# Optimization experiments

Measured on AMD Instinct MI355X. Metric: run time of the kernel, lower is better.

Reference implementation:

```python
"""Hybrid decoder layer: sandwich-normalised parallel token mixers (Griffin RG-LRU branch + sliding-window GQA with attention sinks) merged by per-channel sigmoid gates, followed by a sandwich-normalised squared-ReLU MLP.

Inputs:  x (BATCH, SEQ, D_MODEL) float32, positions (BATCH, SEQ) int32, per-layer weights stacked on a leading DEPTH axis.
Output:  (BATCH, SEQ, D_MODEL).
"""
import jax, jax.numpy as jnp
from jax import lax
import numpy as np

D_MODEL = 2048
BATCH = 4
SEQ = 8192
DEPTH = 1

D_RNN = 2048
N_RNN_BLOCKS = 8
RNN_BLOCK = D_RNN // N_RNN_BLOCKS
CONV_WIDTH = 4
LRU_C = 8.0
N_Q_HEADS = 32
N_KV_HEADS = 4
HEAD_DIM = 64
Q_GROUP = N_Q_HEADS // N_KV_HEADS
WINDOW = 128
ATTN_BLOCK = 128
ROPE_THETA = 10000.0
D_FF = 4 * D_MODEL
RMS_EPS = 1e-6
NEG_INF = -1e30

IN_SPLITS = (D_RNN, D_RNN, N_Q_HEADS * HEAD_DIM, N_KV_HEADS * HEAD_DIM, N_KV_HEADS * HEAD_DIM, D_MODEL, D_MODEL)
IN_OFFSETS = tuple(int(o) for o in np.cumsum(IN_SPLITS)[:-1])
D_IN = int(sum(IN_SPLITS))


def rmsnorm(x, g):
    xf = x.astype(jnp.float32)
    y = xf * lax.rsqrt(jnp.mean(xf * xf, axis=-1, keepdims=True) + RMS_EPS)
    return (y * g.astype(jnp.float32)).astype(x.dtype)


def rope(x, positions):
    half = HEAD_DIM // 2
    inv_freq = ROPE_THETA ** (-jnp.arange(0, HEAD_DIM, 2, dtype=jnp.float32) / HEAD_DIM)
    ang = positions.astype(jnp.float32)[..., None] * inv_freq
    cos = jnp.cos(ang)[:, :, None, :]
    sin = jnp.sin(ang)[:, :, None, :]
    xf = x.astype(jnp.float32)
    x1, x2 = xf[..., :half], xf[..., half:]
    out = jnp.concatenate([x1 * cos - x2 * sin, x2 * cos + x1 * sin], axis=-1)
    return out.astype(x.dtype)


def causal_depthwise_conv(x, w, b):
    S = x.shape[1]
    xp = jnp.pad(x, ((0, 0), (CONV_WIDTH - 1, 0), (0, 0)))
    y = b
    for k in range(CONV_WIDTH):
        y = y + xp[:, k:k + S] * w[k]
    return y


def rg_lru(x, positions, w_a, b_a, w_x, b_x, lam):
    B, S, _ = x.shape
    xf = x.astype(jnp.float32)
    xb = xf.reshape(B, S, N_RNN_BLOCKS, RNN_BLOCK)
    r = jax.nn.sigmoid(jnp.einsum('bsni,nij->bsnj', xb, w_a.astype(jnp.float32)).reshape(B, S, D_RNN) + b_a)
    i = jax.nn.sigmoid(jnp.einsum('bsni,nij->bsnj', xb, w_x.astype(jnp.float32)).reshape(B, S, D_RNN) + b_x)
    log_a = -LRU_C * r * jax.nn.softplus(-lam.astype(jnp.float32))
    a = jnp.exp(log_a)
    mult = jnp.sqrt(-jnp.expm1(2.0 * log_a))
    reset = (positions == 0)[..., None]
    a = jnp.where(reset, 0.0, a)
    mult = jnp.where(reset, 1.0, mult)
    b = mult * (i * xf)

    def combine(left, right):
        a_l, b_l = left
        a_r, b_r = right
        return a_l * a_r, a_r * b_l + b_r

    _, h = lax.associative_scan(combine, (a, b), axis=1)
    return h.astype(x.dtype)


def sliding_window_sink_attention(q, k, v, sinks):
    B, S = q.shape[0], q.shape[1]
    T = ATTN_BLOCK
    NB = S // T
    scale = HEAD_DIM ** -0.5
    qb = q.reshape(B, NB, T, N_KV_HEADS, Q_GROUP, HEAD_DIM) * scale
    kb = k.reshape(B, NB, T, N_KV_HEADS, HEAD_DIM)
    vb = v.reshape(B, NB, T, N_KV_HEADS, HEAD_DIM)
    pad = ((0, 0), (1, 0), (0, 0), (0, 0), (0, 0))
    kk = jnp.concatenate([jnp.pad(kb, pad)[:, :-1], kb], axis=2)
    vv = jnp.concatenate([jnp.pad(vb, pad)[:, :-1], vb], axis=2)
    scores = jnp.einsum('bnqhgd,bnkhd->bnhgqk', qb, kk).astype(jnp.float32)
    qi = jnp.arange(T)[:, None]
    ki = jnp.arange(2 * T)[None, :]
    dist = qi + T - ki
    band = (dist >= 0) & (dist < WINDOW)
    not_pad = (jnp.arange(NB)[:, None, None] > 0) | (ki >= T)[None]
    valid = (band[None] & not_pad)[None, :, None, None]
    scores = jnp.where(valid, scores, NEG_INF)
    sink = sinks.astype(jnp.float32).reshape(N_KV_HEADS, Q_GROUP)[None, None, :, :, None, None]
    m = jnp.maximum(jnp.max(scores, axis=-1, keepdims=True), sink)
    p = jnp.exp(scores - m)
    denom = jnp.sum(p, axis=-1, keepdims=True) + jnp.exp(sink - m)
    probs = (p / denom).astype(v.dtype)
    out = jnp.einsum('bnhgqk,bnkhd->bnqhgd', probs, vv)
    return out.reshape(B, S, N_Q_HEADS * HEAD_DIM)


def setup_inputs(seed: int = 0) -> dict:
    key = jax.random.key(seed)
    ks = jax.random.split(key, 20)
    f32 = jnp.float32
    L = DEPTH

    def nrm(k, shape, scale):
        return jax.random.normal(k, shape, f32) * scale

    def gain(k):
        return 1.0 + 0.05 * jax.random.normal(k, (L, D_MODEL), f32)

    x = jax.random.normal(ks[0], (BATCH, SEQ, D_MODEL), f32)
    positions = jnp.broadcast_to(jnp.arange(SEQ, dtype=jnp.int32)[None, :], (BATCH, SEQ))
    u = jax.random.uniform(ks[9], (L, D_RNN), f32, 0.9, 0.999)
    a0 = u ** (1.0 / LRU_C)
    lru_lambda = jnp.log(a0) - jnp.log1p(-a0)
    return {
        "x": x,
        "positions": positions,
        "norm_mix_pre": gain(ks[1]),
        "w_in": nrm(ks[2], (L, D_MODEL, D_IN), D_MODEL ** -0.5),
        "conv_w": nrm(ks[3], (L, CONV_WIDTH, D_RNN), CONV_WIDTH ** -0.5),
        "conv_b": nrm(ks[4], (L, D_RNN), 0.01),
        "w_rg_a": nrm(ks[5], (L, N_RNN_BLOCKS, RNN_BLOCK, RNN_BLOCK), RNN_BLOCK ** -0.5),
        "b_rg_a": nrm(ks[6], (L, D_RNN), 0.01),
        "w_rg_x": nrm(ks[7], (L, N_RNN_BLOCKS, RNN_BLOCK, RNN_BLOCK), RNN_BLOCK ** -0.5),
        "b_rg_x": nrm(ks[8], (L, D_RNN), 0.01),
        "lru_lambda": lru_lambda,
        "attn_sinks": nrm(ks[10], (L, N_Q_HEADS), 0.5),
        "w_rnn_proj": nrm(ks[11], (L, D_RNN, D_MODEL), D_RNN ** -0.5),
        "w_attn_proj": nrm(ks[12], (L, N_Q_HEADS * HEAD_DIM, D_MODEL), (N_Q_HEADS * HEAD_DIM) ** -0.5),
        "w_out": nrm(ks[13], (L, D_MODEL, D_MODEL), D_MODEL ** -0.5),
        "norm_mix_post": gain(ks[14]),
        "norm_mlp_pre": gain(ks[15]),
        "w_mlp_up": nrm(ks[16], (L, D_MODEL, D_FF), D_MODEL ** -0.5),
        "w_mlp_down": nrm(ks[17], (L, D_FF, D_MODEL), D_FF ** -0.5),
        "norm_mlp_post": gain(ks[18]),
    }


def reference(x, positions, norm_mix_pre, w_in, conv_w, conv_b, w_rg_a, b_rg_a, w_rg_x, b_rg_x, lru_lambda, attn_sinks, w_rnn_proj, w_attn_proj, w_out, norm_mix_post, norm_mlp_pre, w_mlp_up, w_mlp_down, norm_mlp_post):
    B, S, _ = x.shape
    for l in range(DEPTH):
        h = rmsnorm(x, norm_mix_pre[l])
        proj = h @ w_in[l]
        xr, yr, q, k, v, g_rnn, g_attn = jnp.split(proj, IN_OFFSETS, axis=-1)
        xr = causal_depthwise_conv(xr, conv_w[l], conv_b[l])
        xr = rg_lru(xr, positions, w_rg_a[l], b_rg_a[l], w_rg_x[l], b_rg_x[l], lru_lambda[l])
        y_rnn = xr * jax.nn.gelu(yr)
        q = rope(q.reshape(B, S, N_Q_HEADS, HEAD_DIM), positions)
        k = rope(k.reshape(B, S, N_KV_HEADS, HEAD_DIM), positions)
        v = v.reshape(B, S, N_KV_HEADS, HEAD_DIM)
        y_att = sliding_window_sink_attention(q, k, v, attn_sinks[l])
        mix = jax.nn.sigmoid(g_rnn) * (y_rnn @ w_rnn_proj[l]) + jax.nn.sigmoid(g_attn) * (y_att @ w_attn_proj[l])
        x = x + rmsnorm(mix @ w_out[l], norm_mix_post[l])
        h = rmsnorm(x, norm_mlp_pre[l])
        u = jnp.square(jax.nn.relu(h @ w_mlp_up[l]))
        x = x + rmsnorm(u @ w_mlp_down[l], norm_mlp_post[l])
    return x
```

## Files before the change

### kernel.hip

```cpp
#include <hip/hip_runtime.h>
#include <hip/hip_cooperative_groups.h>
#include <cstdio>
#include <cstdint>
namespace cg = cooperative_groups;

#define LAS __attribute__((address_space(3)))
typedef unsigned short bf16_t;
typedef short bf16x8 __attribute__((ext_vector_type(8)));
typedef short s16x4 __attribute__((ext_vector_type(4)));
typedef float f32x4 __attribute__((ext_vector_type(4)));
typedef float f32x2 __attribute__((ext_vector_type(2)));
typedef float f32x16 __attribute__((ext_vector_type(16)));
typedef unsigned u32x4 __attribute__((ext_vector_type(4)));
typedef unsigned u32x2 __attribute__((ext_vector_type(2)));

constexpr int D_MODEL = 2048, BATCH = 4, SEQ = 8192, M_TOK = BATCH * SEQ;
constexpr int D_RNN = 2048, D_FF = 8192, D_IN = 10752;
constexpr int OFF_XR = 0, OFF_YR = 2048, OFF_Q = 4096, OFF_K = 6144, OFF_V = 6400, OFF_GR = 6656, OFF_GA = 8704;
constexpr float RMS_EPS = 1e-6f;
constexpr float LOG2E = 1.4426950408889634f;

constexpr size_t MiB = 1u << 20;
constexpr size_t WS_COS = 0, WS_SIN = 4 * MiB, WS_SUMA = 8 * MiB, WS_SUMB = 10 * MiB, WS_HIN = 12 * MiB;
constexpr size_t WS_WRGA = 14 * MiB, WS_WRGX = 15 * MiB, WS_WIN = 16 * MiB, WS_WRNN = 58 * MiB, WS_WATT = 66 * MiB, WS_WOUT = 74 * MiB;
constexpr size_t WS_WUP = 82 * MiB, WS_WDN = 114 * MiB, WS_P = 146 * MiB, WS_H = 818 * MiB, WS_U = 146 * MiB, WS_D = 658 * MiB, WS_CTL = 946 * MiB, WS_END = 947 * MiB;

constexpr int LDS_BYTES = 147456;
#ifndef REP_G
#define REP_G 1
#endif
#ifndef REP_A
#define REP_A 1
#endif
#ifndef REP_B
#define REP_B 1
#endif
#ifndef REP_C
#define REP_C 1
#endif

typedef __bf16 bf16x2_t __attribute__((ext_vector_type(2)));
__device__ __forceinline__ unsigned cvt_pk_bf16(float lo, float hi) { const f32x2 v = {lo, hi}; const bf16x2_t b = __builtin_convertvector(v, bf16x2_t); return __builtin_bit_cast(unsigned, b); }
__device__ __forceinline__ float bf2f(unsigned short b) { return __uint_as_float(((unsigned)b) << 16); }
__device__ __forceinline__ float bflo(unsigned w) { return __uint_as_float(w << 16); }
__device__ __forceinline__ float bfhi(unsigned w) { return __uint_as_float(w & 0xffff0000u); }
__device__ __forceinline__ float sigmoidf_(float v) { return __builtin_amdgcn_rcpf(1.0f + __builtin_amdgcn_exp2f(-v * LOG2E)); }
__device__ __forceinline__ float gelu_tanh(float v) { const float u = 1.5957691216057308f * (v + 0.044715f * v * v * v); return v * sigmoidf_(u); }
__device__ __forceinline__ float wave_sum(float v) {
#pragma unroll
    for (int o = 1; o < 64; o <<= 1) v += __shfl_xor(v, o);
    return v;
}

namespace pg8 {
constexpr int BM = 256, BK = 64, HALF = 128, HTB = HALF * BK * 2, STAGE_BYTES = 8 * HTB, NXCD = 8, WGM = 8;
__host__ __device__ __forceinline__ int lds_byte(int r, int c) { const int st = (r >> 4) * 2 + (c >> 5), rr = r & 15, cc = c & 31, ob = rr * 64 + cc * 2; return st * 1024 + (ob ^ (((ob >> 9) & 1) << 5)); }
__host__ __device__ __forceinline__ void stage_rc(int b, int& R, int& C) { const int st = b / 1024, sb = b % 1024, swz = sb ^ (((sb >> 9) & 1) << 5); R = (st >> 1) * 16 + swz / 64; C = (st & 1) * 32 + (swz % 64) / 2; }
__host__ __device__ __forceinline__ int perm32(int rho) { const int n = rho >> 4, i = rho & 15; return 8 * (i >> 2) + 4 * n + (i & 3); }

struct Unit { int pm, pn; };
struct Gemm { const bf16_t* A; const bf16_t* Bt; int M, N, K, lda; };

struct StaticOrder {
    int nM, nN, nwg, G, c;
    __device__ void init(int M, int N, int G_, int c_) { nM = M / BM; nN = N / BM; nwg = nM * nN; G = G_; c = c_; }
    __device__ bool next(int i, Unit& u) const {
        const long L = (long)i * G + c; if (L >= nwg) return false;
        int wgid = (int)L; { const int q = nwg / NXCD, r = nwg % NXCD, xcd = wgid % NXCD, off = wgid / NXCD; wgid = (xcd < r ? xcd * (q + 1) : r * (q + 1) + (xcd - r) * q) + off; }
        const int nig = WGM * nN, gid = wgid / nig, fm = gid * WGM, gsz = (nM - fm) < WGM ? (nM - fm) : WGM;
        u.pm = fm + ((wgid % nig) % gsz); u.pn = (wgid % nig) / gsz; return true;
    }
};

struct EpiBf16 {
    static constexpr bool PERM = true;
    bf16_t* O; int ldc; int mode;
    template <int ACT> __device__ __forceinline__ void run(const f32x4 (&acc)[2][2][4][2], const Unit& u, int wr, int wc, int fr, int fq) const {
        const int row0 = u.pm * BM + wr * 64 + fr, col0 = u.pn * BM + wc * 32 + 8 * fq;
#pragma unroll
        for (int ai = 0; ai < 2; ++ai)
#pragma unroll
            for (int m = 0; m < 4; ++m) { bf16_t* rowp = O + (size_t)(row0 + ai * HALF + m * 16) * ldc + col0;
#pragma unroll
                for (int bj = 0; bj < 2; ++bj) { f32x4 v0 = acc[ai][bj][m][0], v1 = acc[ai][bj][m][1];
#pragma unroll
                    for (int e = 0; e < 4; ++e) {
                        if (ACT == 1) { v0[e] = gelu_tanh(v0[e]); v1[e] = gelu_tanh(v1[e]); }
                        if (ACT == 2) { v0[e] = sigmoidf_(v0[e]); v1[e] = sigmoidf_(v1[e]); }
                        if (ACT == 3) { const float a0 = fmaxf(v0[e], 0.f), a1 = fmaxf(v1[e], 0.f); v0[e] = a0 * a0; v1[e] = a1 * a1; }
                    }
                    u32x4 w; w.x = cvt_pk_bf16(v0[0], v0[1]); w.y = cvt_pk_bf16(v0[2], v0[3]); w.z = cvt_pk_bf16(v1[0], v1[1]); w.w = cvt_pk_bf16(v1[2], v1[3]);
                    *(u32x4*)(rowp + bj * HALF) = w; } }
    }
    __device__ __forceinline__ void operator()(const f32x4 (&acc)[2][2][4][2], const Unit& u, int wr, int wc, int fr, int fq) const {
        if (mode == 3) { run<3>(acc, u, wr, wc, fr, fq); return; }
        if (mode == 4) { run<0>(acc, u, wr, wc, fr, fq); return; }
        const int seg = u.pn;
        if (seg >= 8 && seg < 16) run<1>(acc, u, wr, wc, fr, fq);
        else if (seg >= 26) run<2>(acc, u, wr, wc, fr, fq);
        else run<0>(acc, u, wr, wc, fr, fq);
    }
};
struct EpiGate {
    static constexpr bool PERM = true;
    bf16_t* G; const bf16_t* P; int ld;
    __device__ __forceinline__ void operator()(const f32x4 (&acc)[2][2][4][2], const Unit& u, int wr, int wc, int fr, int fq) const {
        const int row0 = u.pm * BM + wr * 64 + fr, col0 = u.pn * BM + wc * 32 + 8 * fq;
#pragma unroll
        for (int ai = 0; ai < 2; ++ai)
#pragma unroll
            for (int m = 0; m < 4; ++m) { const size_t ro = (size_t)(row0 + ai * HALF + m * 16) * ld + col0;
#pragma unroll
                for (int bj = 0; bj < 2; ++bj) { const f32x4 v0 = acc[ai][bj][m][0], v1 = acc[ai][bj][m][1];
                    const u32x4 g = *(const u32x4*)(G + ro + bj * HALF);
                    float o[8];
                    o[0] = bflo(g.x) * v0[0]; o[1] = bfhi(g.x) * v0[1]; o[2] = bflo(g.y) * v0[2]; o[3] = bfhi(g.y) * v0[3];
                    o[4] = bflo(g.z) * v1[0]; o[5] = bfhi(g.z) * v1[1]; o[6] = bflo(g.w) * v1[2]; o[7] = bfhi(g.w) * v1[3];
                    if (P) { const u32x4 p = *(const u32x4*)(P + ro + bj * HALF);
                        o[0] += bflo(p.x); o[1] += bfhi(p.x); o[2] += bflo(p.y); o[3] += bfhi(p.y); o[4] += bflo(p.z); o[5] += bfhi(p.z); o[6] += bflo(p.w); o[7] += bfhi(p.w); }
                    u32x4 w; w.x = cvt_pk_bf16(o[0], o[1]); w.y = cvt_pk_bf16(o[2], o[3]); w.z = cvt_pk_bf16(o[4], o[5]); w.w = cvt_pk_bf16(o[6], o[7]);
                    *(u32x4*)(G + ro + bj * HALF) = w; } }
    }
};
struct EpiF32 {
    static constexpr bool PERM = false;
    float* O; int ldc;
    __device__ __forceinline__ void operator()(const f32x4 (&acc)[2][2][4][2], const Unit& u, int wr, int wc, int fr, int fq) const {
        const int row0 = u.pm * BM + wr * 64 + fr, col0 = u.pn * BM + wc * 32 + 4 * fq;
#pragma unroll
        for (int ai = 0; ai < 2; ++ai)
#pragma unroll
            for (int m = 0; m < 4; ++m) { float* rowp = O + (size_t)(row0 + ai * HALF + m * 16) * ldc + col0;
#pragma unroll
                for (int bj = 0; bj < 2; ++bj)
#pragma unroll
                    for (int n = 0; n < 2; ++n) *(f32x4*)(rowp + bj * HALF + n * 16) = acc[ai][bj][m][n]; }
    }
};

template <class Epi>
__device__ __forceinline__ void gemm_phase(LAS unsigned char* lds, const Gemm g, const StaticOrder& S, const Epi& E) {
    int tid_ = threadIdx.x; asm volatile("" : "+v"(tid_));
    const int tid = tid_, wid = __builtin_amdgcn_readfirstlane(tid >> 6), lane = tid & 63, wr = wid >> 2, wc = wid & 3, fr = lane & 15, fq = lane >> 4;
    const int K = g.K, nt = K / BK, lda = g.lda;
    unsigned voffA[2], voffB[2];
#pragma unroll
    for (int i = 0; i < 2; ++i) { int R, C; stage_rc(tid * 16 + i * 8192, R, C); const int Rb = Epi::PERM ? ((R & ~31) + perm32(R & 31)) : R;
        voffA[i] = (unsigned)(R * lda + C) * 2u; voffB[i] = (unsigned)(Rb * K + C) * 2u; }
    const size_t kstep = (size_t)(BK * 2);
    const size_t hstepA = (size_t)HALF * lda * 2, hstepB = (size_t)HALF * K * 2;
    const size_t tstepA = 2 * hstepA, tstepB = 2 * hstepB;
    const unsigned ldsw = (unsigned)wid * 1024u;
    const int aoff = lds_byte(wr * 64 + fr, fq * 8), boff = lds_byte(wc * 32 + fr, fq * 8);
#define PG8_SA(b, h) (((b) * 2 + (h)) * HTB)
#define PG8_SB(b, h) ((4 + (b) * 2 + (h)) * HTB)
#define PG8_STAGE(bufoff, gbase, voff) do { _Pragma("unroll") for (int _i = 0; _i < 2; ++_i) \
        __builtin_amdgcn_global_load_lds((const unsigned*)((const char*)(gbase) + (voff)[_i]), (LAS unsigned*)(lds + (bufoff) + ldsw + _i * 8192), 16, 0, 0); } while (0)
#define PG8_LDA(dst, b, h) do { _Pragma("unroll") for (int m = 0; m < 4; ++m) _Pragma("unroll") for (int k = 0; k < 2; ++k) dst[m][k] = *(const LAS bf16x8*)(lds + PG8_SA(b, h) + aoff + m * 2048 + k * 1024); } while (0)
#define PG8_LDB(dst, b, h) do { _Pragma("unroll") for (int n = 0; n < 2; ++n) _Pragma("unroll") for (int k = 0; k < 2; ++k) dst[n][k] = *(const LAS bf16x8*)(lds + PG8_SB(b, h) + boff + n * 2048 + k * 1024); } while (0)
#define PG8_MMA(ai, bj, At, Bt) do { __builtin_amdgcn_s_setprio(1); _Pragma("unroll") for (int m = 0; m < 4; ++m) _Pragma("unroll") for (int n = 0; n < 2; ++n) _Pragma("unroll") for (int k = 0; k < 2; ++k) \
        acc[ai][bj][m][n] = __builtin_amdgcn_mfma_f32_16x16x32_bf16(Bt[n][k], At[m][k], acc[ai][bj][m][n], 0, 0, 0); __builtin_amdgcn_s_setprio(0); } while (0)
#define PG8_WAIT_V(n) asm volatile("s_waitcnt vmcnt(" #n ")" ::: "memory")
#define PG8_WAIT_L(n) asm volatile("s_waitcnt lgkmcnt(" #n ")" ::: "memory")
#define PG8_BAR __builtin_amdgcn_s_barrier()
#define PG8_SCHED __builtin_amdgcn_sched_barrier(0)
    Unit cur, nxt; int ui = 0;
    if (!S.next(0, cur)) return;
    f32x4 acc[2][2][4][2];
#pragma unroll
    for (int a = 0; a < 2; ++a)
#pragma unroll
        for (int b = 0; b < 2; ++b)
#pragma unroll
            for (int m = 0; m < 4; ++m)
#pragma unroll
                for (int n = 0; n < 2; ++n) acc[a][b][m][n] = (f32x4){0.f, 0.f, 0.f, 0.f};
    bf16x8 At[4][2], B0[2][2], B1[2][2];
    const char* cA = (const char*)g.A + (size_t)cur.pm * tstepA; const char* cB = (const char*)g.Bt + (size_t)cur.pn * tstepB;
    PG8_STAGE(PG8_SB(0, 0), cB, voffB); PG8_STAGE(PG8_SB(0, 1), cB + hstepB, voffB); PG8_STAGE(PG8_SA(0, 0), cA, voffA); PG8_STAGE(PG8_SA(0, 1), cA + hstepA, voffA);
    if (wr == 1) PG8_BAR;
    PG8_WAIT_V(2); PG8_BAR;
    PG8_STAGE(PG8_SB(1, 0), cB + kstep, voffB); PG8_STAGE(PG8_SA(1, 0), cA + kstep, voffA); PG8_STAGE(PG8_SB(1, 1), cB + hstepB + kstep, voffB);
    PG8_WAIT_V(6); PG8_BAR;
    for (;;) {
        const bool has_next = S.next(ui + 1, nxt);
        const char* nA = has_next ? (const char*)g.A + (size_t)nxt.pm * tstepA : cA; const char* nB = has_next ? (const char*)g.Bt + (size_t)nxt.pn * tstepB : cB;
        for (int t = 0; t < nt; t += 2) {
            const bool last = (t == nt - 2);
            const char* a1 = cA + (size_t)(t + 1) * kstep;
            const char* a2 = last ? nA : cA + (size_t)(t + 2) * kstep; const char* b2 = last ? nB : cB + (size_t)(t + 2) * kstep;
            const char* a3 = a2 + kstep; const char* b3 = b2 + kstep;
            PG8_LDB(B0, 0, 0); PG8_LDB(B1, 0, 1); PG8_SCHED; PG8_LDA(At, 0, 0); PG8_STAGE(PG8_SA(1, 1), a1 + hstepA, voffA);
            PG8_WAIT_V(8); PG8_WAIT_L(0); PG8_BAR; PG8_MMA(0, 0, At, B0); PG8_MMA(0, 1, At, B1); PG8_BAR; PG8_SCHED;
            PG8_LDA(At, 0, 1); PG8_STAGE(PG8_SB(0, 0), b2, voffB); PG8_STAGE(PG8_SB(0, 1), b2 + hstepB, voffB); PG8_STAGE(PG8_SA(0, 0), a2, voffA);
            PG8_WAIT_V(8); PG8_WAIT_L(0); PG8_BAR; PG8_MMA(1, 0, At, B0); PG8_MMA(1, 1, At, B1); PG8_BAR; PG8_SCHED;
            PG8_LDB(B0, 1, 0); PG8_LDB(B1, 1, 1); PG8_SCHED; PG8_LDA(At, 1, 0); PG8_STAGE(PG8_SA(0, 1), a2 + hstepA, voffA);
            PG8_WAIT_V(8); PG8_WAIT_L(0); PG8_BAR; PG8_MMA(0, 0, At, B0); PG8_MMA(0, 1, At, B1); PG8_BAR; PG8_SCHED;
            PG8_LDA(At, 1, 1); PG8_STAGE(PG8_SB(1, 0), b3, voffB); PG8_STAGE(PG8_SB(1, 1), b3 + hstepB, voffB); PG8_STAGE(PG8_SA(1, 0), a3, voffA);
            PG8_WAIT_V(8); PG8_WAIT_L(0); PG8_BAR; PG8_MMA(1, 0, At, B0); PG8_MMA(1, 1, At, B1); PG8_BAR; PG8_SCHED;
        }
        if (wr == 0) PG8_BAR;
        E(acc, cur, wr, wc, fr, fq);
        if (!has_next) break;
#pragma unroll
        for (int a = 0; a < 2; ++a)
#pragma unroll
            for (int b = 0; b < 2; ++b)
#pragma unroll
                for (int m = 0; m < 4; ++m)
#pragma unroll
                    for (int n = 0; n < 2; ++n) acc[a][b][m][n] = (f32x4){0.f, 0.f, 0.f, 0.f};
        cur = nxt; cA = nA; cB = nB; ++ui;
        if (wr == 1) PG8_BAR;
    }
    PG8_WAIT_V(0);
    PG8_BAR;
#undef PG8_SA
#undef PG8_SB
#undef PG8_STAGE
#undef PG8_LDA
#undef PG8_LDB
#undef PG8_MMA
#undef PG8_WAIT_V
#undef PG8_WAIT_L
#undef PG8_BAR
#undef PG8_SCHED
}
}

struct Args {
    const float* x; const int* pos; const float* g_pre; const float* w_in; const float* conv_w; const float* conv_b;
    const float* w_rg_a; const float* b_rg_a; const float* w_rg_x; const float* b_rg_x; const float* lam; const float* sinks;
    const float* w_rnn; const float* w_attn; const float* w_out; const float* g_post; const float* g_mlp_pre;
    const float* w_up; const float* w_down; const float* g_mlp_post;
    float* out; unsigned char* ws;
};

__device__ __forceinline__ void p0_transpose_item(const float* W, int K, int N, bf16_t* WT, LAS float* scr, int item, int lane) {
    const int nblk = N / 32, kb = item / nblk, nb = item % nblk, k0 = 64 * kb, n0 = 32 * nb;
    float tv[32];
#pragma unroll
    for (int i = 0; i < 32; ++i) tv[i] = W[(size_t)(k0 + 2 * i + (lane >> 5)) * N + n0 + (lane & 31)];
#pragma unroll
    for (int i = 0; i < 32; ++i) scr[(2 * i + (lane >> 5)) * 33 + (lane & 31)] = tv[i];
    asm volatile("s_waitcnt lgkmcnt(0)" ::: "memory");
    const int c = lane & 7;
#pragma unroll
    for (int j = 0; j < 4; ++j) { const int n = (lane >> 3) + 8 * j; const LAS float* s = scr + (8 * c) * 33 + n;
        u32x4 o; o.x = cvt_pk_bf16(s[0 * 33], s[1 * 33]); o.y = cvt_pk_bf16(s[2 * 33], s[3 * 33]); o.z = cvt_pk_bf16(s[4 * 33], s[5 * 33]); o.w = cvt_pk_bf16(s[6 * 33], s[7 * 33]);
        *(u32x4*)(WT + (size_t)(n0 + n) * K + k0 + 8 * c) = o; }
    asm volatile("s_waitcnt lgkmcnt(0)" ::: "memory");
}

__device__ __forceinline__ void rms_row_to_bf16(const float* xrow, const float* g, bf16_t* orow, int lane) {
    const f32x4* xr = (const f32x4*)xrow + lane; const f32x4* gr = (const f32x4*)g + lane;
    f32x4 v[8]; float s = 0.f;
#pragma unroll
    for (int j = 0; j < 8; ++j) { v[j] = xr[64 * j]; s += (v[j].x * v[j].x + v[j].y * v[j].y) + (v[j].z * v[j].z + v[j].w * v[j].w); }
    const float rstd = 1.0f / sqrtf(wave_sum(s) * (1.f / D_MODEL) + RMS_EPS);
    u32x2* o8 = (u32x2*)orow + lane;
#pragma unroll
    for (int j = 0; j < 8; ++j) { const f32x4 gg = gr[64 * j]; u32x2 w; w.x = cvt_pk_bf16(v[j].x * rstd * gg.x, v[j].y * rstd * gg.y); w.y = cvt_pk_bf16(v[j].z * rstd * gg.z, v[j].w * rstd * gg.w); o8[64 * j] = w; }
}

constexpr int XC_LD = 264;
constexpr int XC_BYTES = 128 * XC_LD * 2;
__device__ __forceinline__ void rnn_tile(const Args& a, LAS unsigned char* lds, int tile, int nblk) {
    int tid_ = threadIdx.x; asm volatile("" : "+v"(tid_));
    const int tid = tid_, lane = tid & 63, w = __builtin_amdgcn_readfirstlane(tid >> 6), hi = lane >> 5, l32 = lane & 31;
    bf16_t* proj = (bf16_t*)(a.ws + WS_P);
    bf16_t* qbuf = (bf16_t*)a.out;
    LAS bf16_t* xc = (LAS bf16_t*)lds;
    LAS bf16_t* yg = (LAS bf16_t*)(lds + XC_BYTES);
    LAS unsigned* rmask = (LAS unsigned*)(lds + 2 * XC_BYTES);
    const int tok0 = tile * 128, sidx0 = (tile & 63) * 128;
#pragma unroll
    for (int i = 0; i < 8; ++i) { const int p = tid + 512 * i, row = p >> 5, c16 = p & 31;
        *(LAS u32x4*)(yg + row * XC_LD + c16 * 8) = *(const u32x4*)(proj + (size_t)(tok0 + row) * D_IN + OFF_YR + nblk * 256 + c16 * 8); }
    {
        const int cgp = tid & 31, ts = tid >> 5, ch = nblk * 256 + cgp * 8;
        float wk[4][8], bb[8];
#pragma unroll
        for (int k = 0; k < 4; ++k) { const f32x4 w0 = *(const f32x4*)(a.conv_w + k * D_RNN + ch), w1 = *(const f32x4*)(a.conv_w + k * D_RNN + ch + 4);
            wk[k][0] = w0.x; wk[k][1] = w0.y; wk[k][2] = w0.z; wk[k][3] = w0.w; wk[k][4] = w1.x; wk[k][5] = w1.y; wk[k][6] = w1.z; wk[k][7] = w1.w; }
        { const f32x4 b0 = *(const f32x4*)(a.conv_b + ch), b1 = *(const f32x4*)(a.conv_b + ch + 4); bb[0] = b0.x; bb[1] = b0.y; bb[2] = b0.z; bb[3] = b0.w; bb[4] = b1.x; bb[5] = b1.y; bb[6] = b1.z; bb[7] = b1.w; }
        u32x4 raw[11];
#pragma unroll
        for (int j = 0; j < 11; ++j) { const int tl = ts * 8 + j - 3;
            if (sidx0 + tl >= 0) raw[j] = *(const u32x4*)(proj + (size_t)(tok0 + tl) * D_IN + OFF_XR + ch); else raw[j] = (u32x4){0u, 0u, 0u, 0u}; }
#pragma unroll
        for (int j = 0; j < 8; ++j) { float y[8];
#pragma unroll
            for (int e = 0; e < 8; ++e) y[e] = bb[e];
#pragma unroll
            for (int k = 0; k < 4; ++k) { const u32x4 r = raw[j + k];
                y[0] += wk[k][0] * bflo(r.x); y[1] += wk[k][1] * bfhi(r.x); y[2] += wk[k][2] * bflo(r.y); y[3] += wk[k][3] * bfhi(r.y);
                y[4] += wk[k][4] * bflo(r.z); y[5] += wk[k][5] * bfhi(r.z); y[6] += wk[k][6] * bflo(r.w); y[7] += wk[k][7] * bfhi(r.w); }
            u32x4 o; o.x = cvt_pk_bf16(y[0], y[1]); o.y = cvt_pk_bf16(y[2], y[3]); o.z = cvt_pk_bf16(y[4], y[5]); o.w = cvt_pk_bf16(y[6], y[7]);
            *(LAS u32x4*)(xc + (ts * 8 + j) * XC_LD + cgp * 8) = o; }
        if (tid < 128) { const bool z = (a.pos[tok0 + tid] == 0); const unsigned long long bal = __ballot(z); if (lane == 0) { rmask[2 * w] = (unsigned)bal; rmask[2 * w + 1] = (unsigned)(bal >> 32); } }
    }
    __syncthreads();
    const int cl = w * 32 + l32, c = nblk * 256 + cl;
    const bf16_t* wa = (const bf16_t*)(a.ws + WS_WRGA) + (size_t)nblk * 65536 + (size_t)cl * 256 + 8 * hi;
    const bf16_t* wx = (const bf16_t*)(a.ws + WS_WRGX) + (size_t)nblk * 65536 + (size_t)cl * 256 + 8 * hi;
    f32x16 ga[4], gx[4];
#pragma unroll
    for (int mb = 0; mb < 4; ++mb)
#pragma unroll
        for (int i = 0; i < 16; ++i) { ga[mb][i] = 0.f; gx[mb][i] = 0.f; }
    bf16x8 fa[4], fx[4];
#pragma unroll
    for (int p = 0; p < 3; ++p) { fa[p] = *(const bf16x8*)(wa + 16 * p); fx[p] = *(const bf16x8*)(wx + 16 * p); }
#pragma unroll
    for (int kk = 0; kk < 16; ++kk) {
        if (kk + 3 < 16) { fa[(kk + 3) & 3] = *(const bf16x8*)(wa + 16 * (kk + 3)); fx[(kk + 3) & 3] = *(const bf16x8*)(wx + 16 * (kk + 3)); }
#pragma unroll
        for (int mb = 0; mb < 4; ++mb) {
            const bf16x8 af = *(const LAS bf16x8*)(xc + (32 * mb + l32) * XC_LD + 16 * kk + 8 * hi);
            ga[mb] = __builtin_amdgcn_mfma_f32_32x32x16_bf16(af, fa[kk & 3], ga[mb], 0, 0, 0);
            gx[mb] = __builtin_amdgcn_mfma_f32_32x32x16_bf16(af, fx[kk & 3], gx[mb], 0, 0, 0);
        }
    }
    const float bav = a.b_rg_a[c], bxv = a.b_rg_x[c];
    const float nsp = -8.0f * LOG2E * log1pf(expf(-a.lam[c]));
    float H = 0.f, C = 1.f;
#pragma unroll
    for (int mb = 0; mb < 4; ++mb) {
        const unsigned mw = rmask[mb];
        float av[16], bv[16];
#pragma unroll
        for (int i = 0; i < 16; ++i) {
            const int row = 8 * (i >> 2) + 4 * hi + (i & 3);
            const float r = sigmoidf_(ga[mb][i] + bav), ig = sigmoidf_(gx[mb][i] + bxv);
            float aa = __builtin_amdgcn_exp2f(nsp * r);
            float mult = sqrtf(fmaxf(fmaf(-aa, aa, 1.0f), 0.f));
            if ((mw >> row) & 1u) { aa = 0.f; mult = 1.f; }
            const float xv = bf2f(xc[(32 * mb + row) * XC_LD + cl]);
            av[i] = aa; bv[i] = mult * ig * xv;
        }
#pragma unroll
        for (int g = 0; g < 4; ++g) {
            const float As = (av[4 * g] * av[4 * g + 1]) * (av[4 * g + 2] * av[4 * g + 3]);
            const float Bs = ((bv[4 * g] * av[4 * g + 1] + bv[4 * g + 1]) * av[4 * g + 2] + bv[4 * g + 2]) * av[4 * g + 3] + bv[4 * g + 3];
            const float Ao = __shfl_xor(As, 32), Bo = __shfl_xor(Bs, 32);
            const float Alo = hi ? Ao : As, Blo = hi ? Bo : Bs, Ahi = hi ? As : Ao, Bhi = hi ? Bs : Bo;
            float hs = hi ? (H * Alo + Blo) : H, cs = hi ? (C * Alo) : C;
#pragma unroll
            for (int j = 0; j < 4; ++j) { hs = av[4 * g + j] * hs + bv[4 * g + j]; cs *= av[4 * g + j];
                const int li = (32 * mb + 8 * g + 4 * hi + j) * XC_LD + cl;
                const float gy = bf2f(yg[li]);
                xc[li] = (bf16_t)(cvt_pk_bf16(hs * gy, 0.f) & 0xffffu); yg[li] = (bf16_t)(cvt_pk_bf16(cs * gy, 0.f) & 0xffffu); }
            H = (H * Alo + Blo) * Ahi + Bhi; C *= Alo * Ahi;
        }
    }
    if (hi == 0) { ((float*)(a.ws + WS_SUMA))[(size_t)tile * D_RNN + c] = C; ((float*)(a.ws + WS_SUMB))[(size_t)tile * D_RNN + c] = H; }
    __syncthreads();
#pragma unroll
    for (int i = 0; i < 8; ++i) { const int p = tid + 512 * i, row = p >> 5, c16 = p & 31;
        *(u32x4*)(proj + (size_t)(tok0 + row) * D_IN + OFF_YR + nblk * 256 + c16 * 8) = *(const LAS u32x4*)(xc + row * XC_LD + c16 * 8);
        *(u32x4*)(qbuf + (size_t)(tok0 + row) * D_RNN + nblk * 256 + c16 * 8) = *(const LAS u32x4*)(yg + row * XC_LD + c16 * 8); }
    __syncthreads();
}
__device__ __forceinline__ void rnn_fixup(const Args& a, int bx, int G) {
    bf16_t* proj = (bf16_t*)(a.ws + WS_P); const bf16_t* qbuf = (const bf16_t*)a.out; const float* hin = (const float*)(a.ws + WS_HIN);
    int tid_ = threadIdx.x; asm volatile("" : "+v"(tid_));
    for (int idx = bx * 512 + tid_; idx < M_TOK * 256; idx += G * 512) {
        const int row = idx >> 8, c8 = (idx & 255) * 8, tile = row >> 7;
        bf16_t* pp = proj + (size_t)row * D_IN + OFF_YR + c8;
        const u32x4 p = *(const u32x4*)pp, q = *(const u32x4*)(qbuf + (size_t)row * D_RNN + c8);
        const f32x4 h0 = *(const f32x4*)(hin + (size_t)tile * D_RNN + c8), h1 = *(const f32x4*)(hin + (size_t)tile * D_RNN + c8 + 4);
        u32x4 o;
        o.x = cvt_pk_bf16(bflo(p.x) + bflo(q.x) * h0.x, bfhi(p.x) + bfhi(q.x) * h0.y); o.y = cvt_pk_bf16(bflo(p.y) + bflo(q.y) * h0.z, bfhi(p.y) + bfhi(q.y) * h0.w);
        o.z = cvt_pk_bf16(bflo(p.z) + bflo(q.z) * h1.x, bfhi(p.z) + bfhi(q.z) * h1.y); o.w = cvt_pk_bf16(bflo(p.w) + bflo(q.w) * h1.z, bfhi(p.w) + bfhi(q.w) * h1.w);
        *(u32x4*)pp = o;
    }
}

constexpr int KS_LD = 72, VT_LD = 264, VT_OFF = 256 * KS_LD * 2;
__device__ __forceinline__ void attn_item(const Args& a, LAS unsigned char* lds, int item) {
    int tid_ = threadIdx.x; asm volatile("" : "+v"(tid_));
    const int tid = tid_, lane = tid & 63, w = __builtin_amdgcn_readfirstlane(tid >> 6), hi = lane >> 5, l32 = lane & 31;
    const int b = item >> 8, nb = (item >> 2) & 63, hk = item & 3;
    bf16_t* proj = (bf16_t*)(a.ws + WS_P);
    const float* tcos = (const float*)(a.ws + WS_COS); const float* tsin = (const float*)(a.ws + WS_SIN);
    LAS bf16_t* Ks = (LAS bf16_t*)lds; LAS bf16_t* Vt = (LAS bf16_t*)(lds + VT_OFF);
    const int tok0 = b * SEQ + nb * 128;
    {
        const int key = tid >> 1, part = tid & 1;
        if (nb == 0 && key < 128) {
            const u32x4 z = (u32x4){0u, 0u, 0u, 0u};
            *(LAS u32x4*)(Ks + key * KS_LD + 16 * part) = z; *(LAS u32x4*)(Ks + key * KS_LD + 16 * part + 8) = z;
            *(LAS u32x4*)(Ks + key * KS_LD + 32 + 16 * part) = z; *(LAS u32x4*)(Ks + key * KS_LD + 32 + 16 * part + 8) = z;
#pragma unroll
            for (int e = 0; e < 32; ++e) Vt[(32 * part + e) * VT_LD + key] = 0;
        } else {
            const int tok = tok0 - 128 + key;
            const bf16_t* ksrc = proj + (size_t)tok * D_IN + OFF_K + hk * 64 + 16 * part;
            const u32x4 x1a = *(const u32x4*)(ksrc), x1b = *(const u32x4*)(ksrc + 8), x2a = *(const u32x4*)(ksrc + 32), x2b = *(const u32x4*)(ksrc + 40);
            float x1[16], x2[16], cs[16], sn[16];
            x1[0] = bflo(x1a.x); x1[1] = bfhi(x1a.x); x1[2] = bflo(x1a.y); x1[3] = bfhi(x1a.y); x1[4] = bflo(x1a.z); x1[5] = bfhi(x1a.z); x1[6] = bflo(x1a.w); x1[7] = bfhi(x1a.w);
            x1[8] = bflo(x1b.x); x1[9] = bfhi(x1b.x); x1[10] = bflo(x1b.y); x1[11] = bfhi(x1b.y); x1[12] = bflo(x1b.z); x1[13] = bfhi(x1b.z); x1[14] = bflo(x1b.w); x1[15] = bfhi(x1b.w);
            x2[0] = bflo(x2a.x); x2[1] = bfhi(x2a.x); x2[2] = bflo(x2a.y); x2[3] = bfhi(x2a.y); x2[4] = bflo(x2a.z); x2[5] = bfhi(x2a.z); x2[6] = bflo(x2a.w); x2[7] = bfhi(x2a.w);
            x2[8] = bflo(x2b.x); x2[9] = bfhi(x2b.x); x2[10] = bflo(x2b.y); x2[11] = bfhi(x2b.y); x2[12] = bflo(x2b.z); x2[13] = bfhi(x2b.z); x2[14] = bflo(x2b.w); x2[15] = bfhi(x2b.w);
#pragma unroll
            for (int q4 = 0; q4 < 4; ++q4) { const f32x4 cv = *(const f32x4*)(tcos + (size_t)tok * 32 + 16 * part + 4 * q4), sv = *(const f32x4*)(tsin + (size_t)tok * 32 + 16 * part + 4 * q4);
                cs[4 * q4] = cv.x; cs[4 * q4 + 1] = cv.y; cs[4 * q4 + 2] = cv.z; cs[4 * q4 + 3] = cv.w; sn[4 * q4] = sv.x; sn[4 * q4 + 1] = sv.y; sn[4 * q4 + 2] = sv.z; sn[4 * q4 + 3] = sv.w; }
            float o1[16], o2[16];
#pragma unroll
            for (int e = 0; e < 16; ++e) { o1[e] = x1[e] * cs[e] - x2[e] * sn[e]; o2[e] = x2[e] * cs[e] + x1[e] * sn[e]; }
            u32x4 wv;
            wv.x = cvt_pk_bf16(o1[0], o1[1]); wv.y = cvt_pk_bf16(o1[2], o1[3]); wv.z = cvt_pk_bf16(o1[4], o1[5]); wv.w = cvt_pk_bf16(o1[6], o1[7]); *(LAS u32x4*)(Ks + key * KS_LD + 16 * part) = wv;
            wv.x = cvt_pk_bf16(o1[8], o1[9]); wv.y = cvt_pk_bf16(o1[10], o1[11]); wv.z = cvt_pk_bf16(o1[12], o1[13]); wv.w = cvt_pk_bf16(o1[14], o1[15]); *(LAS u32x4*)(Ks + key * KS_LD + 16 * part + 8) = wv;
            wv.x = cvt_pk_bf16(o2[0], o2[1]); wv.y = cvt_pk_bf16(o2[2], o2[3]); wv.z = cvt_pk_bf16(o2[4], o2[5]); wv.w = cvt_pk_bf16(o2[6], o2[7]); *(LAS u32x4*)(Ks + key * KS_LD + 32 + 16 * part) = wv;
            wv.x = cvt_pk_bf16(o2[8], o2[9]); wv.y = cvt_pk_bf16(o2[10], o2[11]); wv.z = cvt_pk_bf16(o2[12], o2[13]); wv.w = cvt_pk_bf16(o2[14], o2[15]); *(LAS u32x4*)(Ks + key * KS_LD + 32 + 16 * part + 8) = wv;
            const bf16_t* vsrc = proj + (size_t)tok * D_IN + OFF_V + hk * 64 + 32 * part;
#pragma unroll
            for (int q4 = 0; q4 < 4; ++q4) { const u32x4 vv = *(const u32x4*)(vsrc + 8 * q4); LAS bf16_t* vd = Vt + (32 * part + 8 * q4) * VT_LD + key;
                vd[0 * VT_LD] = (bf16_t)(vv.x & 0xffffu); vd[1 * VT_LD] = (bf16_t)(vv.x >> 16); vd[2 * VT_LD] = (bf16_t)(vv.y & 0xffffu); vd[3 * VT_LD] = (bf16_t)(vv.y >> 16);
                vd[4 * VT_LD] = (bf16_t)(vv.z & 0xffffu); vd[5 * VT_LD] = (bf16_t)(vv.z >> 16); vd[6 * VT_LD] = (bf16_t)(vv.w & 0xffffu); vd[7 * VT_LD] = (bf16_t)(vv.w >> 16); }
        }
    }
    __syncthreads();
    const int hq = hk * 8 + w;
    const float sink2 = a.sinks[hq] * LOG2E;
    const float CS = 0.125f * LOG2E;
#pragma unroll 1
    for (int qq = 0; qq < 4; ++qq) {
        const int tokq = tok0 + 32 * qq + l32;
        const bf16_t* qsrc = proj + (size_t)tokq * D_IN + OFF_Q + hq * 64;
        bf16_t* osrc = (bf16_t*)(a.ws + WS_H) + (size_t)tokq * 2048 + hq * 64;
        bf16x8 qf[4];
        {
            u32x4 raw[4];
#pragma unroll
            for (int dd = 0; dd < 4; ++dd) raw[dd] = *(const u32x4*)(qsrc + 16 * dd + 8 * hi);
#pragma unroll
            for (int d2 = 0; d2 < 2; ++d2) {
                const float* cp = tcos + (size_t)tokq * 32 + 16 * d2 + 8 * hi; const float* sp = tsin + (size_t)tokq * 32 + 16 * d2 + 8 * hi;
                const f32x4 c0 = *(const f32x4*)cp, c1 = *(const f32x4*)(cp + 4), s0 = *(const f32x4*)sp, s1 = *(const f32x4*)(sp + 4);
                const float cs[8] = {c0.x, c0.y, c0.z, c0.w, c1.x, c1.y, c1.z, c1.w}, sn[8] = {s0.x, s0.y, s0.z, s0.w, s1.x, s1.y, s1.z, s1.w};
                const u32x4 r1 = raw[d2], r2 = raw[d2 + 2];
                const float x1[8] = {bflo(r1.x), bfhi(r1.x), bflo(r1.y), bfhi(r1.y), bflo(r1.z), bfhi(r1.z), bflo(r1.w), bfhi(r1.w)};
                const float x2[8] = {bflo(r2.x), bfhi(r2.x), bflo(r2.y), bfhi(r2.y), bflo(r2.z), bfhi(r2.z), bflo(r2.w), bfhi(r2.w)};
                float o1[8], o2[8];
#pragma unroll
                for (int e = 0; e < 8; ++e) { o1[e] = x1[e] * cs[e] - x2[e] * sn[e]; o2[e] = x2[e] * cs[e] + x1[e] * sn[e]; }
                u32x4 w1, w2;
                w1.x = cvt_pk_bf16(o1[0], o1[1]); w1.y = cvt_pk_bf16(o1[2], o1[3]); w1.z = cvt_pk_bf16(o1[4], o1[5]); w1.w = cvt_pk_bf16(o1[6], o1[7]);
                w2.x = cvt_pk_bf16(o2[0], o2[1]); w2.y = cvt_pk_bf16(o2[2], o2[3]); w2.z = cvt_pk_bf16(o2[4], o2[5]); w2.w = cvt_pk_bf16(o2[6], o2[7]);
                qf[d2] = __builtin_bit_cast(bf16x8, w1); qf[d2 + 2] = __builtin_bit_cast(bf16x8, w2);
            }
        }
        f32x16 s[5];
#pragma unroll
        for (int kbi = 0; kbi < 5; ++kbi) {
#pragma unroll
            for (int i = 0; i < 16; ++i) s[kbi][i] = 0.f;
            const LAS bf16_t* kp = Ks + (32 * (qq + kbi) + l32) * KS_LD + 8 * hi;
#pragma unroll
            for (int dd = 0; dd < 4; ++dd) { const bf16x8 kf = *(const LAS bf16x8*)(kp + 16 * dd); s[kbi] = __builtin_amdgcn_mfma_f32_32x32x16_bf16(kf, qf[dd], s[kbi], 0, 0, 0); }
        }
        if (nb == 0) {
#pragma unroll
            for (int kbi = 0; kbi < 4; ++kbi) if (qq + kbi < 4) {
#pragma unroll
                for (int i = 0; i < 16; ++i) s[kbi][i] = -1e30f; }
        }
        const int tq = l32 - 4 * hi;
#pragma unroll
        for (int i = 0; i < 16; ++i) { const int rr = 8 * (i >> 2) + (i & 3); s[0][i] = (rr > tq) ? s[0][i] : -1e30f; s[4][i] = (rr <= tq) ? s[4][i] : -1e30f; }
        float mx = -1e30f;
#pragma unroll
        for (int kbi = 0; kbi < 5; ++kbi)
#pragma unroll
            for (int i = 0; i < 16; i += 2) mx = fmaxf(mx, fmaxf(s[kbi][i], s[kbi][i + 1]));
        mx = fmaxf(mx, __shfl_xor(mx, 32)); mx = fmaxf(mx * CS, sink2);
        const float nmx = -mx;
        float lsum = 0.f;
        bf16x8 pk[5][2];
#pragma unroll
        for (int kbi = 0; kbi < 5; ++kbi) {
#pragma unroll
            for (int i = 0; i < 16; ++i) { const float p = __builtin_amdgcn_exp2f(fmaf(s[kbi][i], CS, nmx)); s[kbi][i] = p; lsum += p; }
#pragma unroll
            for (int j2 = 0; j2 < 2; ++j2) { u32x4 pw;
                pw.x = cvt_pk_bf16(s[kbi][8 * j2 + 0], s[kbi][8 * j2 + 1]); pw.y = cvt_pk_bf16(s[kbi][8 * j2 + 2], s[kbi][8 * j2 + 3]);
                pw.z = cvt_pk_bf16(s[kbi][8 * j2 + 4], s[kbi][8 * j2 + 5]); pw.w = cvt_pk_bf16(s[kbi][8 * j2 + 6], s[kbi][8 * j2 + 7]);
                pk[kbi][j2] = __builtin_bit_cast(bf16x8, pw); }
        }
        lsum += __shfl_xor(lsum, 32); lsum += __builtin_amdgcn_exp2f(sink2 - mx);
        const float inv = 1.0f / lsum;
        f32x16 o[2];
#pragma unroll
        for (int db = 0; db < 2; ++db)
#pragma unroll
            for (int i = 0; i < 16; ++i) o[db][i] = 0.f;
#pragma unroll
        for (int kbi = 0; kbi < 5; ++kbi)
#pragma unroll
            for (int j2 = 0; j2 < 2; ++j2)
#pragma unroll
                for (int db = 0; db < 2; ++db) {
                    const LAS bf16_t* vp = Vt + (32 * db + l32) * VT_LD + 32 * (qq + kbi) + 16 * j2 + 4 * hi;
                    const s16x4 lo = *(const LAS s16x4*)vp, hh = *(const LAS s16x4*)(vp + 8);
                    const bf16x8 vf = (bf16x8){lo[0], lo[1], lo[2], lo[3], hh[0], hh[1], hh[2], hh[3]};
                    o[db] = __builtin_amdgcn_mfma_f32_32x32x16_bf16(vf, pk[kbi][j2], o[db], 0, 0, 0);
                }
#pragma unroll
        for (int db = 0; db < 2; ++db)
#pragma unroll
            for (int g = 0; g < 4; ++g) { u32x2 wv; wv.x = cvt_pk_bf16(o[db][4 * g] * inv, o[db][4 * g + 1] * inv); wv.y = cvt_pk_bf16(o[db][4 * g + 2] * inv, o[db][4 * g + 3] * inv);
                *(u32x2*)(osrc + 32 * db + 8 * g + 4 * hi) = wv; }
    }
    __syncthreads();
}

__device__ __forceinline__ void grid_barrier(unsigned* ctr, unsigned target) {
    asm volatile("s_waitcnt vmcnt(0) lgkmcnt(0)" ::: "memory");
    __syncthreads();
    if (threadIdx.x == 0) {
        __builtin_amdgcn_fence(__ATOMIC_RELEASE, "agent");
        asm volatile("s_waitcnt vmcnt(0)" ::: "memory");
        __hip_atomic_fetch_add(ctr, 1u, __ATOMIC_RELAXED, __HIP_MEMORY_SCOPE_AGENT);
        while (__hip_atomic_load(ctr, __ATOMIC_RELAXED, __HIP_MEMORY_SCOPE_AGENT) < target) __builtin_amdgcn_s_sleep(2);
        __builtin_amdgcn_fence(__ATOMIC_ACQUIRE, "agent");
        asm volatile("s_waitcnt vmcnt(0)" ::: "memory");
    }
    __syncthreads();
}
#define GRID_SYNC() do { ++bar_k; grid_barrier(bar_ctr, bar_k * (unsigned)gridDim.x); } while (0)
__global__ void __launch_bounds__(512, 2) fwd_megakernel(Args a) {
    extern __shared__ __attribute__((aligned(16))) unsigned char lds_raw[];
    LAS unsigned char* lds = (LAS unsigned char*)lds_raw;
    cg::grid_group grid = cg::this_grid();
    const int tid = threadIdx.x, lane = tid & 63, wave = __builtin_amdgcn_readfirstlane(tid >> 6);
    const int G = gridDim.x, bx = blockIdx.x;
    const int gw = bx * 8 + wave, NGW = G * 8;
    bf16_t* proj = (bf16_t*)(a.ws + WS_P);
    bf16_t* Hb = (bf16_t*)(a.ws + WS_H);
    unsigned* bar_ctr = (unsigned*)(a.ws + WS_CTL); unsigned bar_k = 0;
    grid.sync();

    for (int rep_ = 0; rep_ < REP_A; ++rep_) {
    {
        LAS float* scr = (LAS float*)(lds + wave * 16384);
        constexpr int I_IN = (D_MODEL / 64) * (D_IN / 32), I_SQ = (2048 / 64) * (2048 / 32), I_UP = (D_MODEL / 64) * (D_FF / 32), I_DN = (D_FF / 64) * (D_MODEL / 32), I_RG = 8 * 32;
        constexpr int NITEMS = I_IN + 3 * I_SQ + I_UP + I_DN + 2 * I_RG;
        for (int it = gw; it < NITEMS; it += NGW) {
            int r = it;
            if (r < I_IN) { p0_transpose_item(a.w_in, D_MODEL, D_IN, (bf16_t*)(a.ws + WS_WIN), scr, r, lane); continue; } r -= I_IN;
            if (r < I_SQ) { p0_transpose_item(a.w_rnn, 2048, 2048, (bf16_t*)(a.ws + WS_WRNN), scr, r, lane); continue; } r -= I_SQ;
            if (r < I_SQ) { p0_transpose_item(a.w_attn, 2048, 2048, (bf16_t*)(a.ws + WS_WATT), scr, r, lane); continue; } r -= I_SQ;
            if (r < I_SQ) { p0_transpose_item(a.w_out, 2048, 2048, (bf16_t*)(a.ws + WS_WOUT), scr, r, lane); continue; } r -= I_SQ;
            if (r < I_UP) { p0_transpose_item(a.w_up, D_MODEL, D_FF, (bf16_t*)(a.ws + WS_WUP), scr, r, lane); continue; } r -= I_UP;
            if (r < I_DN) { p0_transpose_item(a.w_down, D_FF, D_MODEL, (bf16_t*)(a.ws + WS_WDN), scr, r, lane); continue; } r -= I_DN;
            if (r < I_RG) { const int nb = r >> 5; p0_transpose_item(a.w_rg_a + (size_t)nb * 65536, 256, 256, (bf16_t*)(a.ws + WS_WRGA) + (size_t)nb * 65536, scr, r & 31, lane); continue; } r -= I_RG;
            { const int nb = r >> 5; p0_transpose_item(a.w_rg_x + (size_t)nb * 65536, 256, 256, (bf16_t*)(a.ws + WS_WRGX) + (size_t)nb * 65536, scr, r & 31, lane); }
        }
        for (int m = gw; m < M_TOK; m += NGW) rms_row_to_bf16(a.x + (size_t)m * D_MODEL, a.g_pre, Hb + (size_t)m * D_MODEL, lane);
        float* tcos = (float*)(a.ws + WS_COS); float* tsin = (float*)(a.ws + WS_SIN);
        for (int i = bx * 512 + tid; i < M_TOK * 32; i += G * 512) {
            const int tok = i >> 5, f = i & 31;
            const float inv_freq = exp2f(-(float)f * (13.287712379549449f / 32.0f));
            const float ang = (float)a.pos[tok] * inv_freq;
            float sv, cv; sincosf(ang, &sv, &cv); tcos[i] = cv; tsin[i] = sv;
        }
    }
    GRID_SYNC();
    }
    for (int rep_ = 0; rep_ < REP_G; ++rep_) {
    {
        pg8::Gemm g{Hb, (const bf16_t*)(a.ws + WS_WIN), M_TOK, D_IN, D_MODEL, D_MODEL}; pg8::StaticOrder S; S.init(M_TOK, D_IN, G, bx);
        pg8::EpiBf16 E{proj, D_IN, 0};
        pg8::gemm_phase<pg8::EpiBf16>(lds, g, S, E);
    }
    GRID_SYNC();
    }
    for (int rep_ = 0; rep_ < REP_B; ++rep_) {
    for (int it = bx; it < 256 * 8; it += G) rnn_tile(a, lds, it >> 3, it & 7);
    GRID_SYNC();
    }
    for (int rep_ = 0; rep_ < REP_C; ++rep_) {
    {
        if (tid < 32) {
            const int gi = bx * 32 + tid;
            if (gi < BATCH * D_RNN) {
                const int b = gi / D_RNN, ch = gi % D_RNN;
                const float* sa = (const float*)(a.ws + WS_SUMA) + (size_t)b * 64 * D_RNN + ch; const float* sb = (const float*)(a.ws + WS_SUMB) + (size_t)b * 64 * D_RNN + ch;
                float* hin = (float*)(a.ws + WS_HIN) + (size_t)b * 64 * D_RNN + ch;
                float H = 0.f;
                for (int j0 = 0; j0 < 64; j0 += 8) {
                    float av[8], bv[8];
#pragma unroll
                    for (int j = 0; j < 8; ++j) { av[j] = sa[(size_t)(j0 + j) * D_RNN]; bv[j] = sb[(size_t)(j0 + j) * D_RNN]; }
#pragma unroll
                    for (int j = 0; j < 8; ++j) { hin[(size_t)(j0 + j) * D_RNN] = H; H = H * av[j] + bv[j]; }
                }
            }
        }
        for (int it = bx; it < 1024; it += G) attn_item(a, lds, it);
    }
    GRID_SYNC();
    }
    rnn_fixup(a, bx, G);
    GRID_SYNC();
    {
        pg8::StaticOrder S; S.init(M_TOK, D_MODEL, G, bx);
        { pg8::Gemm g{proj + OFF_YR, (const bf16_t*)(a.ws + WS_WRNN), M_TOK, D_MODEL, D_RNN, D_IN};
          pg8::EpiGate E{proj + OFF_GR, nullptr, D_IN}; pg8::gemm_phase<pg8::EpiGate>(lds, g, S, E); }
        { pg8::Gemm g{Hb, (const bf16_t*)(a.ws + WS_WATT), M_TOK, D_MODEL, 2048, 2048};
          pg8::EpiGate E{proj + OFF_GA, proj + OFF_GR, D_IN}; pg8::gemm_phase<pg8::EpiGate>(lds, g, S, E); }
    }
    GRID_SYNC();
    for (int rep_ = 0; rep_ < REP_G; ++rep_) {
    {
        pg8::Gemm g{proj + OFF_GA, (const bf16_t*)(a.ws + WS_WOUT), M_TOK, D_MODEL, D_MODEL, D_IN}; pg8::StaticOrder S; S.init(M_TOK, D_MODEL, G, bx);
        pg8::EpiBf16 E{proj + OFF_XR, D_IN, 4}; pg8::gemm_phase<pg8::EpiBf16>(lds, g, S, E);
    }
    GRID_SYNC();
    }
    for (int m = gw; m < M_TOK; m += NGW) {
        f32x4* tr = (f32x4*)(a.out + (size_t)m * D_MODEL) + lane; const f32x4* xr = (const f32x4*)(a.x + (size_t)m * D_MODEL) + lane;
        const u32x2* tb = (const u32x2*)(proj + (size_t)m * D_IN + OFF_XR) + lane;
        const f32x4* g1 = (const f32x4*)a.g_post + lane; const f32x4* g2 = (const f32x4*)a.g_mlp_pre + lane;
        f32x4 v[8]; float s = 0.f;
#pragma unroll
        for (int j = 0; j < 8; ++j) { const u32x2 t2 = tb[64 * j]; v[j] = (f32x4){bflo(t2.x), bfhi(t2.x), bflo(t2.y), bfhi(t2.y)}; s += (v[j].x * v[j].x + v[j].y * v[j].y) + (v[j].z * v[j].z + v[j].w * v[j].w); }
        const float rstd = 1.0f / sqrtf(wave_sum(s) * (1.f / D_MODEL) + RMS_EPS);
        float s2 = 0.f;
#pragma unroll
        for (int j = 0; j < 8; ++j) { const f32x4 xx = xr[64 * j], gg = g1[64 * j]; v[j] = xx + v[j] * rstd * gg; tr[64 * j] = v[j]; s2 += (v[j].x * v[j].x + v[j].y * v[j].y) + (v[j].z * v[j].z + v[j].w * v[j].w); }
        const float rstd2 = 1.0f / sqrtf(wave_sum(s2) * (1.f / D_MODEL) + RMS_EPS);
        u32x2* o8 = (u32x2*)(Hb + (size_t)m * D_MODEL) + lane;
#pragma unroll
        for (int j = 0; j < 8; ++j) { const f32x4 gg = g2[64 * j]; u32x2 w; w.x = cvt_pk_bf16(v[j].x * rstd2 * gg.x, v[j].y * rstd2 * gg.y); w.y = cvt_pk_bf16(v[j].z * rstd2 * gg.z, v[j].w * rstd2 * gg.w); o8[64 * j] = w; }
    }
    GRID_SYNC();
    for (int rep_ = 0; rep_ < REP_G; ++rep_) {
    {
        pg8::Gemm g{Hb, (const bf16_t*)(a.ws + WS_WUP), M_TOK, D_FF, D_MODEL, D_MODEL}; pg8::StaticOrder S; S.init(M_TOK, D_FF, G, bx);
        pg8::EpiBf16 E{(bf16_t*)(a.ws + WS_U), D_FF, 3}; pg8::gemm_phase<pg8::EpiBf16>(lds, g, S, E);
    }
    GRID_SYNC();
    }
    for (int rep_ = 0; rep_ < REP_G; ++rep_) {
    {
        pg8::Gemm g{(const bf16_t*)(a.ws + WS_U), (const bf16_t*)(a.ws + WS_WDN), M_TOK, D_MODEL, D_FF, D_FF}; pg8::StaticOrder S; S.init(M_TOK, D_MODEL, G, bx);
        pg8::EpiBf16 E{(bf16_t*)(a.ws + WS_D), D_MODEL, 4}; pg8::gemm_phase<pg8::EpiBf16>(lds, g, S, E);
    }
    GRID_SYNC();
    }
    for (int m = gw; m < M_TOK; m += NGW) {
        f32x4* orow = (f32x4*)(a.out + (size_t)m * D_MODEL) + lane; const u32x2* dr = (const u32x2*)((const bf16_t*)(a.ws + WS_D) + (size_t)m * D_MODEL) + lane;
        const f32x4* g1 = (const f32x4*)a.g_mlp_post + lane;
        f32x4 v[8]; float s = 0.f;
#pragma unroll
        for (int j = 0; j < 8; ++j) { const u32x2 t2 = dr[64 * j]; v[j] = (f32x4){bflo(t2.x), bfhi(t2.x), bflo(t2.y), bfhi(t2.y)}; s += (v[j].x * v[j].x + v[j].y * v[j].y) + (v[j].z * v[j].z + v[j].w * v[j].w); }
        const float rstd = 1.0f / sqrtf(wave_sum(s) * (1.f / D_MODEL) + RMS_EPS);
#pragma unroll
        for (int j = 0; j < 8; ++j) { const f32x4 gg = g1[64 * j]; orow[64 * j] = orow[64 * j] + v[j] * rstd * gg; }
    }
}

extern "C" void kernel_launch(void* const* d_in, const int* in_sizes, int n_in, void* d_out, int out_size, void* d_ws, size_t ws_size, hipStream_t stream) {
    static int grid_blocks = 0;
    if (grid_blocks == 0) {
        if (n_in != 20 || in_sizes[0] != M_TOK * D_MODEL || out_size != M_TOK * D_MODEL || ws_size < WS_END) {
            fprintf(stderr, "kernel_launch: unexpected shapes: n_in %d in0 %d out %d ws %zu (need %zu)\n", n_in, n_in > 0 ? in_sizes[0] : -1, out_size, ws_size, (size_t)WS_END); grid_blocks = -1; return; }
        int dev = 0, cus = 0, per_cu = 0;
        (void)hipGetDevice(&dev);
        (void)hipDeviceGetAttribute(&cus, hipDeviceAttributeMultiprocessorCount, dev);
        if (hipFuncSetAttribute((const void*)fwd_megakernel, hipFuncAttributeMaxDynamicSharedMemorySize, LDS_BYTES) != hipSuccess) fprintf(stderr, "kernel_launch: hipFuncSetAttribute failed\n");
        if (hipOccupancyMaxActiveBlocksPerMultiprocessor(&per_cu, (const void*)fwd_megakernel, 512, LDS_BYTES) != hipSuccess || per_cu < 1) { fprintf(stderr, "kernel_launch: occupancy query gave %d\n", per_cu); per_cu = 1; }
        (void)hipGetLastError();
        grid_blocks = cus * per_cu;
    }
    if (grid_blocks < 0) return;
    Args a{};
    a.x = (const float*)d_in[0]; a.pos = (const int*)d_in[1]; a.g_pre = (const float*)d_in[2]; a.w_in = (const float*)d_in[3]; a.conv_w = (const float*)d_in[4]; a.conv_b = (const float*)d_in[5];
    a.w_rg_a = (const float*)d_in[6]; a.b_rg_a = (const float*)d_in[7]; a.w_rg_x = (const float*)d_in[8]; a.b_rg_x = (const float*)d_in[9]; a.lam = (const float*)d_in[10]; a.sinks = (const float*)d_in[11];
    a.w_rnn = (const float*)d_in[12]; a.w_attn = (const float*)d_in[13]; a.w_out = (const float*)d_in[14]; a.g_post = (const float*)d_in[15]; a.g_mlp_pre = (const float*)d_in[16];
    a.w_up = (const float*)d_in[17]; a.w_down = (const float*)d_in[18]; a.g_mlp_post = (const float*)d_in[19];
    a.out = (float*)d_out; a.ws = (unsigned char*)d_ws;
    if (hipMemsetAsync((char*)d_ws + WS_CTL, 0, 256, stream) != hipSuccess) { fprintf(stderr, "kernel_launch: memset failed\n"); return; }
    void* args[] = {&a};
    hipError_t e = hipLaunchCooperativeKernel((const void*)fwd_megakernel, dim3(grid_blocks), dim3(512), args, LDS_BYTES, stream);
    if (e != hipSuccess) fprintf(stderr, "cooperative launch failed: %s (grid %d)\n", hipGetErrorString(e), grid_blocks);
}
```

Baseline: 4.782 ms.

## Restructure megakernel staging: bf16 residual, coalesced attention I/O, folded RG-LRU gate constants

Several unrelated changes land together. The GEMM main loop now issues global-to-LDS stages before the LDS fragment reads. The RG-LRU gate weights are pre-scaled by -log2e and the biases folded into the accumulator init, so the sigmoid becomes a bare exp2+rcp, and the reset mask is handled in a rare fixup pass. Attention Q loads and output stores go through per-wave LDS staging for coalescing, with rope tables cached in LDS and Q for the next chunk prefetched. The intermediate residual is stored as bf16 in a separate buffer instead of fp32 in the output, the out-projection writes to Hb, and the initial grid.sync is dropped. The cost is reduced precision on the residual path and more LDS use.

```diff
diff --git a/kernel.hip b/kernel.hip
--- a/kernel.hip
+++ b/kernel.hip
@@ -23,7 +23,7 @@
 constexpr size_t MiB = 1u << 20;
 constexpr size_t WS_COS = 0, WS_SIN = 4 * MiB, WS_SUMA = 8 * MiB, WS_SUMB = 10 * MiB, WS_HIN = 12 * MiB;
 constexpr size_t WS_WRGA = 14 * MiB, WS_WRGX = 15 * MiB, WS_WIN = 16 * MiB, WS_WRNN = 58 * MiB, WS_WATT = 66 * MiB, WS_WOUT = 74 * MiB;
-constexpr size_t WS_WUP = 82 * MiB, WS_WDN = 114 * MiB, WS_P = 146 * MiB, WS_H = 818 * MiB, WS_U = 146 * MiB, WS_D = 658 * MiB, WS_CTL = 946 * MiB, WS_END = 947 * MiB;
+constexpr size_t WS_WUP = 82 * MiB, WS_WDN = 114 * MiB, WS_P = 146 * MiB, WS_H = 818 * MiB, WS_U = 146 * MiB, WS_D = 818 * MiB, WS_X1 = 658 * MiB, WS_CTL = 946 * MiB, WS_END = 947 * MiB;
 
 constexpr int LDS_BYTES = 147456;
 #ifndef REP_G
@@ -190,13 +190,13 @@
             const char* a1 = cA + (size_t)(t + 1) * kstep;
             const char* a2 = last ? nA : cA + (size_t)(t + 2) * kstep; const char* b2 = last ? nB : cB + (size_t)(t + 2) * kstep;
             const char* a3 = a2 + kstep; const char* b3 = b2 + kstep;
-            PG8_LDB(B0, 0, 0); PG8_LDB(B1, 0, 1); PG8_SCHED; PG8_LDA(At, 0, 0); PG8_STAGE(PG8_SA(1, 1), a1 + hstepA, voffA);
+            PG8_STAGE(PG8_SA(1, 1), a1 + hstepA, voffA); PG8_SCHED; PG8_LDB(B0, 0, 0); PG8_LDB(B1, 0, 1); PG8_SCHED; PG8_LDA(At, 0, 0);
             PG8_WAIT_V(8); PG8_WAIT_L(0); PG8_BAR; PG8_MMA(0, 0, At, B0); PG8_MMA(0, 1, At, B1); PG8_BAR; PG8_SCHED;
-            PG8_LDA(At, 0, 1); PG8_STAGE(PG8_SB(0, 0), b2, voffB); PG8_STAGE(PG8_SB(0, 1), b2 + hstepB, voffB); PG8_STAGE(PG8_SA(0, 0), a2, voffA);
+            PG8_STAGE(PG8_SB(0, 0), b2, voffB); PG8_STAGE(PG8_SB(0, 1), b2 + hstepB, voffB); PG8_STAGE(PG8_SA(0, 0), a2, voffA); PG8_SCHED; PG8_LDA(At, 0, 1);
             PG8_WAIT_V(8); PG8_WAIT_L(0); PG8_BAR; PG8_MMA(1, 0, At, B0); PG8_MMA(1, 1, At, B1); PG8_BAR; PG8_SCHED;
-            PG8_LDB(B0, 1, 0); PG8_LDB(B1, 1, 1); PG8_SCHED; PG8_LDA(At, 1, 0); PG8_STAGE(PG8_SA(0, 1), a2 + hstepA, voffA);
+            PG8_STAGE(PG8_SA(0, 1), a2 + hstepA, voffA); PG8_SCHED; PG8_LDB(B0, 1, 0); PG8_LDB(B1, 1, 1); PG8_SCHED; PG8_LDA(At, 1, 0);
             PG8_WAIT_V(8); PG8_WAIT_L(0); PG8_BAR; PG8_MMA(0, 0, At, B0); PG8_MMA(0, 1, At, B1); PG8_BAR; PG8_SCHED;
-            PG8_LDA(At, 1, 1); PG8_STAGE(PG8_SB(1, 0), b3, voffB); PG8_STAGE(PG8_SB(1, 1), b3 + hstepB, voffB); PG8_STAGE(PG8_SA(1, 0), a3, voffA);
+            PG8_STAGE(PG8_SB(1, 0), b3, voffB); PG8_STAGE(PG8_SB(1, 1), b3 + hstepB, voffB); PG8_STAGE(PG8_SA(1, 0), a3, voffA); PG8_SCHED; PG8_LDA(At, 1, 1);
             PG8_WAIT_V(8); PG8_WAIT_L(0); PG8_BAR; PG8_MMA(1, 0, At, B0); PG8_MMA(1, 1, At, B1); PG8_BAR; PG8_SCHED;
         }
         if (wr == 0) PG8_BAR;
@@ -236,13 +236,13 @@
     float* out; unsigned char* ws;
 };
 
-__device__ __forceinline__ void p0_transpose_item(const float* W, int K, int N, bf16_t* WT, LAS float* scr, int item, int lane) {
+__device__ __forceinline__ void p0_transpose_item(const float* W, int K, int N, bf16_t* WT, LAS float* scr, int item, int lane, float scale = 1.0f) {
     const int nblk = N / 32, kb = item / nblk, nb = item % nblk, k0 = 64 * kb, n0 = 32 * nb;
     float tv[32];
 #pragma unroll
     for (int i = 0; i < 32; ++i) tv[i] = W[(size_t)(k0 + 2 * i + (lane >> 5)) * N + n0 + (lane & 31)];
 #pragma unroll
-    for (int i = 0; i < 32; ++i) scr[(2 * i + (lane >> 5)) * 33 + (lane & 31)] = tv[i];
+    for (int i = 0; i < 32; ++i) scr[(2 * i + (lane >> 5)) * 33 + (lane & 31)] = tv[i] * scale;
     asm volatile("s_waitcnt lgkmcnt(0)" ::: "memory");
     const int c = lane & 7;
 #pragma unroll
@@ -302,19 +302,20 @@
     }
     __syncthreads();
     const int cl = w * 32 + l32, c = nblk * 256 + cl;
-    const bf16_t* wa = (const bf16_t*)(a.ws + WS_WRGA) + (size_t)nblk * 65536 + (size_t)cl * 256 + 8 * hi;
-    const bf16_t* wx = (const bf16_t*)(a.ws + WS_WRGX) + (size_t)nblk * 65536 + (size_t)cl * 256 + 8 * hi;
+    const bf16_t* wa = (const bf16_t*)(a.ws + WS_WRGA) + ((size_t)((nblk * 8 + w) * 16) * 64 + lane) * 8;
+    const bf16_t* wx = (const bf16_t*)(a.ws + WS_WRGX) + ((size_t)((nblk * 8 + w) * 16) * 64 + lane) * 8;
+    const float bav = -LOG2E * a.b_rg_a[c], bxv = -LOG2E * a.b_rg_x[c];
     f32x16 ga[4], gx[4];
 #pragma unroll
     for (int mb = 0; mb < 4; ++mb)
 #pragma unroll
-        for (int i = 0; i < 16; ++i) { ga[mb][i] = 0.f; gx[mb][i] = 0.f; }
+        for (int i = 0; i < 16; ++i) { ga[mb][i] = bav; gx[mb][i] = bxv; }
     bf16x8 fa[4], fx[4];
 #pragma unroll
-    for (int p = 0; p < 3; ++p) { fa[p] = *(const bf16x8*)(wa + 16 * p); fx[p] = *(const bf16x8*)(wx + 16 * p); }
+    for (int p = 0; p < 3; ++p) { fa[p] = *(const bf16x8*)(wa + 512 * p); fx[p] = *(const bf16x8*)(wx + 512 * p); }
 #pragma unroll
     for (int kk = 0; kk < 16; ++kk) {
-        if (kk + 3 < 16) { fa[(kk + 3) & 3] = *(const bf16x8*)(wa + 16 * (kk + 3)); fx[(kk + 3) & 3] = *(const bf16x8*)(wx + 16 * (kk + 3)); }
+        if (kk + 3 < 16) { fa[(kk + 3) & 3] = *(const bf16x8*)(wa + 512 * (kk + 3)); fx[(kk + 3) & 3] = *(const bf16x8*)(wx + 512 * (kk + 3)); }
 #pragma unroll
         for (int mb = 0; mb < 4; ++mb) {
             const bf16x8 af = *(const LAS bf16x8*)(xc + (32 * mb + l32) * XC_LD + 16 * kk + 8 * hi);
@@ -322,22 +323,25 @@
             gx[mb] = __builtin_amdgcn_mfma_f32_32x32x16_bf16(af, fx[kk & 3], gx[mb], 0, 0, 0);
         }
     }
-    const float bav = a.b_rg_a[c], bxv = a.b_rg_x[c];
     const float nsp = -8.0f * LOG2E * log1pf(expf(-a.lam[c]));
     float H = 0.f, C = 1.f;
 #pragma unroll
     for (int mb = 0; mb < 4; ++mb) {
-        const unsigned mw = rmask[mb];
+        const unsigned mw = (unsigned)__builtin_amdgcn_readfirstlane((int)rmask[mb]);
         float av[16], bv[16];
 #pragma unroll
         for (int i = 0; i < 16; ++i) {
             const int row = 8 * (i >> 2) + 4 * hi + (i & 3);
-            const float r = sigmoidf_(ga[mb][i] + bav), ig = sigmoidf_(gx[mb][i] + bxv);
-            float aa = __builtin_amdgcn_exp2f(nsp * r);
-            float mult = sqrtf(fmaxf(fmaf(-aa, aa, 1.0f), 0.f));
-            if ((mw >> row) & 1u) { aa = 0.f; mult = 1.f; }
+            const float r = __builtin_amdgcn_rcpf(1.0f + __builtin_amdgcn_exp2f(ga[mb][i])), ig = __builtin_amdgcn_rcpf(1.0f + __builtin_amdgcn_exp2f(gx[mb][i]));
+            const float aa = __builtin_amdgcn_exp2f(nsp * r);
+            const float mult = __builtin_amdgcn_sqrtf(fmaf(-aa, aa, 1.0f));
             const float xv = bf2f(xc[(32 * mb + row) * XC_LD + cl]);
             av[i] = aa; bv[i] = mult * ig * xv;
+        }
+        if (mw != 0u) {
+#pragma unroll
+            for (int i = 0; i < 16; ++i) { const int row = 8 * (i >> 2) + 4 * hi + (i & 3);
+                if ((mw >> row) & 1u) { const float ig = __builtin_amdgcn_rcpf(1.0f + __builtin_amdgcn_exp2f(gx[mb][i])); av[i] = 0.f; bv[i] = ig * bf2f(xc[(32 * mb + row) * XC_LD + cl]); } }
         }
 #pragma unroll
         for (int g = 0; g < 4; ++g) {
@@ -378,6 +382,8 @@
 }
 
 constexpr int KS_LD = 72, VT_LD = 264, VT_OFF = 256 * KS_LD * 2;
+constexpr int TAB_LDB = 144, TC_OFF = VT_OFF + 64 * VT_LD * 2, TS_OFF = TC_OFF + 128 * TAB_LDB, ST_OFF = TS_OFF + 128 * TAB_LDB, ST_LDB = 144, ST_WAVE = 32 * ST_LDB;
+static_assert(ST_OFF + 8 * ST_WAVE <= LDS_BYTES, "attention LDS map");
 __device__ __forceinline__ void attn_item(const Args& a, LAS unsigned char* lds, int item) {
     int tid_ = threadIdx.x; asm volatile("" : "+v"(tid_));
     const int tid = tid_, lane = tid & 63, w = __builtin_amdgcn_readfirstlane(tid >> 6), hi = lane >> 5, l32 = lane & 31;
@@ -386,6 +392,15 @@
     const float* tcos = (const float*)(a.ws + WS_COS); const float* tsin = (const float*)(a.ws + WS_SIN);
     LAS bf16_t* Ks = (LAS bf16_t*)lds; LAS bf16_t* Vt = (LAS bf16_t*)(lds + VT_OFF);
     const int tok0 = b * SEQ + nb * 128;
+    const int hq = hk * 8 + w;
+    const float sink2 = a.sinks[hq] * LOG2E;
+    const float CS = 0.125f * LOG2E;
+    u32x4 qraw[4];
+    LAS unsigned char* stage = lds + ST_OFF + w * ST_WAVE;
+    const int st_rw = ((lane >> 3) * ST_LDB) + (lane & 7) * 16;
+#define ATT_LOADQ(QQ) do { const bf16_t* qp_ = proj + (size_t)(tok0 + 32 * (QQ) + (lane >> 3)) * D_IN + OFF_Q + hq * 64 + 8 * (lane & 7); \
+        _Pragma("unroll") for (int it = 0; it < 4; ++it) qraw[it] = *(const u32x4*)(qp_ + (size_t)(8 * it) * D_IN); } while (0)
+    ATT_LOADQ(0);
     {
         const int key = tid >> 1, part = tid & 1;
         if (nb == 0 && key < 128) {
@@ -421,37 +436,40 @@
                 vd[4 * VT_LD] = (bf16_t)(vv.z & 0xffffu); vd[5 * VT_LD] = (bf16_t)(vv.z >> 16); vd[6 * VT_LD] = (bf16_t)(vv.w & 0xffffu); vd[7 * VT_LD] = (bf16_t)(vv.w >> 16); }
         }
     }
+#pragma unroll
+    for (int i = 0; i < 2; ++i) { const int idx = tid + 512 * i, tk = idx >> 3, f4 = idx & 7;
+        *(LAS f32x4*)(lds + TC_OFF + tk * TAB_LDB + f4 * 16) = *(const f32x4*)(tcos + (size_t)tok0 * 32 + idx * 4);
+        *(LAS f32x4*)(lds + TS_OFF + tk * TAB_LDB + f4 * 16) = *(const f32x4*)(tsin + (size_t)tok0 * 32 + idx * 4); }
     __syncthreads();
-    const int hq = hk * 8 + w;
-    const float sink2 = a.sinks[hq] * LOG2E;
-    const float CS = 0.125f * LOG2E;
 #pragma unroll 1
     for (int qq = 0; qq < 4; ++qq) {
-        const int tokq = tok0 + 32 * qq + l32;
-        const bf16_t* qsrc = proj + (size_t)tokq * D_IN + OFF_Q + hq * 64;
-        bf16_t* osrc = (bf16_t*)(a.ws + WS_H) + (size_t)tokq * 2048 + hq * 64;
+        bf16_t* obase = (bf16_t*)(a.ws + WS_H) + (size_t)(tok0 + 32 * qq + (lane >> 3)) * 2048 + hq * 64 + 8 * (lane & 7);
         bf16x8 qf[4];
-        {
-            u32x4 raw[4];
-#pragma unroll
-            for (int dd = 0; dd < 4; ++dd) raw[dd] = *(const u32x4*)(qsrc + 16 * dd + 8 * hi);
-#pragma unroll
-            for (int d2 = 0; d2 < 2; ++d2) {
-                const float* cp = tcos + (size_t)tokq * 32 + 16 * d2 + 8 * hi; const float* sp = tsin + (size_t)tokq * 32 + 16 * d2 + 8 * hi;
-                const f32x4 c0 = *(const f32x4*)cp, c1 = *(const f32x4*)(cp + 4), s0 = *(const f32x4*)sp, s1 = *(const f32x4*)(sp + 4);
-                const float cs[8] = {c0.x, c0.y, c0.z, c0.w, c1.x, c1.y, c1.z, c1.w}, sn[8] = {s0.x, s0.y, s0.z, s0.w, s1.x, s1.y, s1.z, s1.w};
-                const u32x4 r1 = raw[d2], r2 = raw[d2 + 2];
-                const float x1[8] = {bflo(r1.x), bfhi(r1.x), bflo(r1.y), bfhi(r1.y), bflo(r1.z), bfhi(r1.z), bflo(r1.w), bfhi(r1.w)};
-                const float x2[8] = {bflo(r2.x), bfhi(r2.x), bflo(r2.y), bfhi(r2.y), bflo(r2.z), bfhi(r2.z), bflo(r2.w), bfhi(r2.w)};
-                float o1[8], o2[8];
-#pragma unroll
-                for (int e = 0; e < 8; ++e) { o1[e] = x1[e] * cs[e] - x2[e] * sn[e]; o2[e] = x2[e] * cs[e] + x1[e] * sn[e]; }
-                u32x4 w1, w2;
-                w1.x = cvt_pk_bf16(o1[0], o1[1]); w1.y = cvt_pk_bf16(o1[2], o1[3]); w1.z = cvt_pk_bf16(o1[4], o1[5]); w1.w = cvt_pk_bf16(o1[6], o1[7]);
-                w2.x = cvt_pk_bf16(o2[0], o2[1]); w2.y = cvt_pk_bf16(o2[2], o2[3]); w2.z = cvt_pk_bf16(o2[4], o2[5]); w2.w = cvt_pk_bf16(o2[6], o2[7]);
-                qf[d2] = __builtin_bit_cast(bf16x8, w1); qf[d2 + 2] = __builtin_bit_cast(bf16x8, w2);
-            }
-        }
+#pragma unroll
+        for (int it = 0; it < 4; ++it) *(LAS u32x4*)(stage + st_rw + it * 8 * ST_LDB) = qraw[it];
+        u32x4 qfr[4]; f32x4 qc[4], qs[4];
+#pragma unroll
+        for (int dd = 0; dd < 4; ++dd) qfr[dd] = *(const LAS u32x4*)(stage + l32 * ST_LDB + (16 * dd + 8 * hi) * 2);
+#pragma unroll
+        for (int d2 = 0; d2 < 2; ++d2) { const int to = (32 * qq + l32) * TAB_LDB + (16 * d2 + 8 * hi) * 4;
+            qc[2 * d2] = *(const LAS f32x4*)(lds + TC_OFF + to); qc[2 * d2 + 1] = *(const LAS f32x4*)(lds + TC_OFF + to + 16);
+            qs[2 * d2] = *(const LAS f32x4*)(lds + TS_OFF + to); qs[2 * d2 + 1] = *(const LAS f32x4*)(lds + TS_OFF + to + 16); }
+#pragma unroll
+        for (int d2 = 0; d2 < 2; ++d2) {
+            const f32x4 c0 = qc[2 * d2], c1 = qc[2 * d2 + 1], s0 = qs[2 * d2], s1 = qs[2 * d2 + 1];
+            const float cs[8] = {c0.x, c0.y, c0.z, c0.w, c1.x, c1.y, c1.z, c1.w}, sn[8] = {s0.x, s0.y, s0.z, s0.w, s1.x, s1.y, s1.z, s1.w};
+            const u32x4 r1 = qfr[d2], r2 = qfr[d2 + 2];
+            const float x1[8] = {bflo(r1.x), bfhi(r1.x), bflo(r1.y), bfhi(r1.y), bflo(r1.z), bfhi(r1.z), bflo(r1.w), bfhi(r1.w)};
+            const float x2[8] = {bflo(r2.x), bfhi(r2.x), bflo(r2.y), bfhi(r2.y), bflo(r2.z), bfhi(r2.z), bflo(r2.w), bfhi(r2.w)};
+            float o1[8], o2[8];
+#pragma unroll
+            for (int e = 0; e < 8; ++e) { o1[e] = x1[e] * cs[e] - x2[e] * sn[e]; o2[e] = x2[e] * cs[e] + x1[e] * sn[e]; }
+            u32x4 w1, w2;
+            w1.x = cvt_pk_bf16(o1[0], o1[1]); w1.y = cvt_pk_bf16(o1[2], o1[3]); w1.z = cvt_pk_bf16(o1[4], o1[5]); w1.w = cvt_pk_bf16(o1[6], o1[7]);
+            w2.x = cvt_pk_bf16(o2[0], o2[1]); w2.y = cvt_pk_bf16(o2[2], o2[3]); w2.z = cvt_pk_bf16(o2[4], o2[5]); w2.w = cvt_pk_bf16(o2[6], o2[7]);
+            qf[d2] = __builtin_bit_cast(bf16x8, w1); qf[d2 + 2] = __builtin_bit_cast(bf16x8, w2);
+        }
+        if (qq < 3) ATT_LOADQ(qq + 1);
         f32x16 s[5];
 #pragma unroll
         for (int kbi = 0; kbi < 5; ++kbi) {
@@ -511,9 +529,12 @@
         for (int db = 0; db < 2; ++db)
 #pragma unroll
             for (int g = 0; g < 4; ++g) { u32x2 wv; wv.x = cvt_pk_bf16(o[db][4 * g] * inv, o[db][4 * g + 1] * inv); wv.y = cvt_pk_bf16(o[db][4 * g + 2] * inv, o[db][4 * g + 3] * inv);
-                *(u32x2*)(osrc + 32 * db + 8 * g + 4 * hi) = wv; }
+                *(LAS u32x2*)(stage + l32 * ST_LDB + (32 * db + 8 * g + 4 * hi) * 2) = wv; }
+#pragma unroll
+        for (int it = 0; it < 4; ++it) { const u32x4 ov = *(const LAS u32x4*)(stage + st_rw + it * 8 * ST_LDB); *(u32x4*)(obase + (size_t)(8 * it) * 2048) = ov; }
     }
     __syncthreads();
+#undef ATT_LOADQ
 }
 
 __device__ __forceinline__ void grid_barrier(unsigned* ctr, unsigned target) {
@@ -529,6 +550,7 @@
     }
     __syncthreads();
 }
+#define GRID_SYNC_CG() do { asm volatile("s_waitcnt vmcnt(0) lgkmcnt(0)" ::: "memory"); grid.sync(); __builtin_amdgcn_fence(__ATOMIC_ACQUIRE, "agent"); asm volatile("s_waitcnt vmcnt(0)" ::: "memory"); } while (0)
 #define GRID_SYNC() do { ++bar_k; grid_barrier(bar_ctr, bar_k * (unsigned)gridDim.x); } while (0)
 __global__ void __launch_bounds__(512, 2) fwd_megakernel(Args a) {
     extern __shared__ __attribute__((aligned(16))) unsigned char lds_raw[];
@@ -540,13 +562,12 @@
     bf16_t* proj = (bf16_t*)(a.ws + WS_P);
     bf16_t* Hb = (bf16_t*)(a.ws + WS_H);
     unsigned* bar_ctr = (unsigned*)(a.ws + WS_CTL); unsigned bar_k = 0;
-    grid.sync();
 
     for (int rep_ = 0; rep_ < REP_A; ++rep_) {
     {
         LAS float* scr = (LAS float*)(lds + wave * 16384);
-        constexpr int I_IN = (D_MODEL / 64) * (D_IN / 32), I_SQ = (2048 / 64) * (2048 / 32), I_UP = (D_MODEL / 64) * (D_FF / 32), I_DN = (D_FF / 64) * (D_MODEL / 32), I_RG = 8 * 32;
-        constexpr int NITEMS = I_IN + 3 * I_SQ + I_UP + I_DN + 2 * I_RG;
+        constexpr int I_IN = (D_MODEL / 64) * (D_IN / 32), I_SQ = (2048 / 64) * (2048 / 32), I_UP = (D_MODEL / 64) * (D_FF / 32), I_DN = (D_FF / 64) * (D_MODEL / 32);
+        constexpr int NITEMS = I_IN + 3 * I_SQ + I_UP + I_DN;
         for (int it = gw; it < NITEMS; it += NGW) {
             int r = it;
             if (r < I_IN) { p0_transpose_item(a.w_in, D_MODEL, D_IN, (bf16_t*)(a.ws + WS_WIN), scr, r, lane); continue; } r -= I_IN;
@@ -554,9 +575,16 @@
             if (r < I_SQ) { p0_transpose_item(a.w_attn, 2048, 2048, (bf16_t*)(a.ws + WS_WATT), scr, r, lane); continue; } r -= I_SQ;
             if (r < I_SQ) { p0_transpose_item(a.w_out, 2048, 2048, (bf16_t*)(a.ws + WS_WOUT), scr, r, lane); continue; } r -= I_SQ;
             if (r < I_UP) { p0_transpose_item(a.w_up, D_MODEL, D_FF, (bf16_t*)(a.ws + WS_WUP), scr, r, lane); continue; } r -= I_UP;
-            if (r < I_DN) { p0_transpose_item(a.w_down, D_FF, D_MODEL, (bf16_t*)(a.ws + WS_WDN), scr, r, lane); continue; } r -= I_DN;
-            if (r < I_RG) { const int nb = r >> 5; p0_transpose_item(a.w_rg_a + (size_t)nb * 65536, 256, 256, (bf16_t*)(a.ws + WS_WRGA) + (size_t)nb * 65536, scr, r & 31, lane); continue; } r -= I_RG;
-            { const int nb = r >> 5; p0_transpose_item(a.w_rg_x + (size_t)nb * 65536, 256, 256, (bf16_t*)(a.ws + WS_WRGX) + (size_t)nb * 65536, scr, r & 31, lane); }
+            p0_transpose_item(a.w_down, D_FF, D_MODEL, (bf16_t*)(a.ws + WS_WDN), scr, r, lane);
+        }
+        for (int v = bx * 512 + tid; v < 2 * 65536; v += G * 512) {
+            const int gate = v >> 16, r = v & 65535, ln = r & 63, kk = (r >> 6) & 15, wv = (r >> 10) & 7, nb = r >> 13;
+            const float* src = (gate ? a.w_rg_x : a.w_rg_a) + (size_t)nb * 65536 + (size_t)(16 * kk + 8 * (ln >> 5)) * 256 + 32 * wv + (ln & 31);
+            float e[8];
+#pragma unroll
+            for (int q = 0; q < 8; ++q) e[q] = src[q * 256] * (-LOG2E);
+            u32x4 o; o.x = cvt_pk_bf16(e[0], e[1]); o.y = cvt_pk_bf16(e[2], e[3]); o.z = cvt_pk_bf16(e[4], e[5]); o.w = cvt_pk_bf16(e[6], e[7]);
+            *(u32x4*)((bf16_t*)(a.ws + (gate ? WS_WRGX : WS_WRGA)) + (size_t)r * 8) = o;
         }
         for (int m = gw; m < M_TOK; m += NGW) rms_row_to_bf16(a.x + (size_t)m * D_MODEL, a.g_pre, Hb + (size_t)m * D_MODEL, lane);
         float* tcos = (float*)(a.ws + WS_COS); float* tsin = (float*)(a.ws + WS_SIN);
@@ -567,7 +595,7 @@
             float sv, cv; sincosf(ang, &sv, &cv); tcos[i] = cv; tsin[i] = sv;
         }
     }
-    GRID_SYNC();
+    GRID_SYNC_CG();
     }
     for (int rep_ = 0; rep_ < REP_G; ++rep_) {
     {
@@ -616,13 +644,13 @@
     for (int rep_ = 0; rep_ < REP_G; ++rep_) {
     {
         pg8::Gemm g{proj + OFF_GA, (const bf16_t*)(a.ws + WS_WOUT), M_TOK, D_MODEL, D_MODEL, D_IN}; pg8::StaticOrder S; S.init(M_TOK, D_MODEL, G, bx);
-        pg8::EpiBf16 E{proj + OFF_XR, D_IN, 4}; pg8::gemm_phase<pg8::EpiBf16>(lds, g, S, E);
+        pg8::EpiBf16 E{Hb, D_MODEL, 4}; pg8::gemm_phase<pg8::EpiBf16>(lds, g, S, E);
     }
     GRID_SYNC();
     }
     for (int m = gw; m < M_TOK; m += NGW) {
-        f32x4* tr = (f32x4*)(a.out + (size_t)m * D_MODEL) + lane; const f32x4* xr = (const f32x4*)(a.x + (size_t)m * D_MODEL) + lane;
-        const u32x2* tb = (const u32x2*)(proj + (size_t)m * D_IN + OFF_XR) + lane;
+        const f32x4* xr = (const f32x4*)(a.x + (size_t)m * D_MODEL) + lane;
+        const u32x2* tb = (const u32x2*)(Hb + (size_t)m * D_MODEL) + lane; u32x2* x1w = (u32x2*)((bf16_t*)(a.ws + WS_X1) + (size_t)m * D_MODEL) + lane;
         const f32x4* g1 = (const f32x4*)a.g_post + lane; const f32x4* g2 = (const f32x4*)a.g_mlp_pre + lane;
         f32x4 v[8]; float s = 0.f;
 #pragma unroll
@@ -630,7 +658,9 @@
         const float rstd = 1.0f / sqrtf(wave_sum(s) * (1.f / D_MODEL) + RMS_EPS);
         float s2 = 0.f;
 #pragma unroll
-        for (int j = 0; j < 8; ++j) { const f32x4 xx = xr[64 * j], gg = g1[64 * j]; v[j] = xx + v[j] * rstd * gg; tr[64 * j] = v[j]; s2 += (v[j].x * v[j].x + v[j].y * v[j].y) + (v[j].z * v[j].z + v[j].w * v[j].w); }
+        for (int j = 0; j < 8; ++j) { const f32x4 xx = xr[64 * j], gg = g1[64 * j]; v[j] = xx + v[j] * rstd * gg;
+            u32x2 w1; w1.x = cvt_pk_bf16(v[j].x, v[j].y); w1.y = cvt_pk_bf16(v[j].z, v[j].w); x1w[64 * j] = w1;
+            s2 += (v[j].x * v[j].x + v[j].y * v[j].y) + (v[j].z * v[j].z + v[j].w * v[j].w); }
         const float rstd2 = 1.0f / sqrtf(wave_sum(s2) * (1.f / D_MODEL) + RMS_EPS);
         u32x2* o8 = (u32x2*)(Hb + (size_t)m * D_MODEL) + lane;
 #pragma unroll
@@ -653,13 +683,13 @@
     }
     for (int m = gw; m < M_TOK; m += NGW) {
         f32x4* orow = (f32x4*)(a.out + (size_t)m * D_MODEL) + lane; const u32x2* dr = (const u32x2*)((const bf16_t*)(a.ws + WS_D) + (size_t)m * D_MODEL) + lane;
-        const f32x4* g1 = (const f32x4*)a.g_mlp_post + lane;
+        const f32x4* g1 = (const f32x4*)a.g_mlp_post + lane; const u32x2* x1b = (const u32x2*)((const bf16_t*)(a.ws + WS_X1) + (size_t)m * D_MODEL) + lane;
         f32x4 v[8]; float s = 0.f;
 #pragma unroll
         for (int j = 0; j < 8; ++j) { const u32x2 t2 = dr[64 * j]; v[j] = (f32x4){bflo(t2.x), bfhi(t2.x), bflo(t2.y), bfhi(t2.y)}; s += (v[j].x * v[j].x + v[j].y * v[j].y) + (v[j].z * v[j].z + v[j].w * v[j].w); }
         const float rstd = 1.0f / sqrtf(wave_sum(s) * (1.f / D_MODEL) + RMS_EPS);
 #pragma unroll
-        for (int j = 0; j < 8; ++j) { const f32x4 gg = g1[64 * j]; orow[64 * j] = orow[64 * j] + v[j] * rstd * gg; }
+        for (int j = 0; j < 8; ++j) { const f32x4 gg = g1[64 * j]; const u32x2 x2 = x1b[64 * j]; const f32x4 x1 = (f32x4){bflo(x2.x), bfhi(x2.x), bflo(x2.y), bfhi(x2.y)}; orow[64 * j] = x1 + v[j] * rstd * gg; }
     }
 }
 
```

New measurement: 4.697 ms. No clear change (-1.8%).
